# Performance work log

Measured on AMD Instinct MI355X. Metric: run time of the kernel, lower is better.

## Reference

```python
"""Hybrid decoder layer: macaron half-step SwiGLU FFN, then parallel head groups
(causal multi-scale pooling mixer | S5 diagonal complex state-space mixer) fed by one
combined input projection and merged by concatenation into one output projection,
then a second half-step SwiGLU FFN, then a final RMSNorm.

Inputs:  x (BATCH, SEQ, D_MODEL) float32 plus the parameters built in setup_inputs().
Output:  (BATCH, SEQ, D_MODEL).
"""
import math
import jax, jax.numpy as jnp
from jax import lax

D_MODEL = 4096
BATCH = 8
SEQ = 2048
DEPTH = 1

MIX_WIDTH = D_MODEL
POOL_WIDTH = MIX_WIDTH // 2
SSM_WIDTH = MIX_WIDTH - POOL_WIDTH
POOL_WINDOWS = (2, 4, 8, 16)
POOL_GROUPS = len(POOL_WINDOWS)
POOL_GROUP_WIDTH = POOL_WIDTH // POOL_GROUPS
SSM_GROUP_CH = 16
SSM_GROUPS = SSM_WIDTH // SSM_GROUP_CH
SSM_STATE = 64
D_FF = ((8 * D_MODEL // 3 + 255) // 256) * 256
DT_MIN = 1e-3
DT_MAX = 1e-1
NORM_EPS = 1e-6


def rms_norm(x, g):
    xf = x.astype(jnp.float32)
    y = xf * lax.rsqrt(jnp.mean(xf * xf, axis=-1, keepdims=True) + NORM_EPS)
    return (y * g.astype(jnp.float32)).astype(x.dtype)


def swiglu_ffn(h, w_gate, w_up, w_down):
    return (jax.nn.silu(h @ w_gate) * (h @ w_up)) @ w_down


def causal_multiscale_pool(z, w_pool, pool_scale):
    """PoolFormer mixer, causal: per channel group g, trailing mean over POOL_WINDOWS[g]
    positions (cumulative-sum form, count excludes padding) minus the token itself,
    then a per-group linear map and a per-channel scale. z: (B, S, POOL_WIDTH)."""
    b, s, _ = z.shape
    zf = z.astype(jnp.float32).reshape(b, s, POOL_GROUPS, POOL_GROUP_WIDTH)
    cs = jnp.cumsum(zf, axis=1)
    t = jnp.arange(s)
    diffs = []
    for g, w in enumerate(POOL_WINDOWS):
        c = cs[:, :, g]
        lagged = jnp.pad(c[:, : s - w], ((0, 0), (w, 0), (0, 0)))
        cnt = jnp.minimum(t + 1, w).astype(jnp.float32)[None, :, None]
        diffs.append((c - lagged) / cnt - zf[:, :, g])
    d = jnp.stack(diffs, axis=2).astype(z.dtype)
    out = jnp.einsum("bsgc,gcd->bsgd", d, w_pool).reshape(b, s, POOL_WIDTH)
    return out * pool_scale


def _ssm_combine(e1, e2):
    a1, b1 = e1
    a2, b2 = e2
    return a1 * a2, a2 * b1 + b2


def s5_mixer(z, lam_re, lam_im, log_dt, b_re, b_im, c_re, c_im, d_skip, w_glu, b_glu):
    """S5 layer: SSM_GROUPS groups of 16 channels, each driving one 64-dim complex
    diagonal state (MIMO), ZOH discretisation with per-group step, parallel scan over
    positions, y = Re(C x) + D u, then GELU and a sigmoid-gated GLU. z: (B,S,SSM_WIDTH)."""
    b, s, _ = z.shape
    u = z.astype(jnp.float32).reshape(b, s, SSM_GROUPS, SSM_GROUP_CH)
    lam = lax.complex(lam_re.astype(jnp.float32), lam_im.astype(jnp.float32))
    dt = jnp.exp(log_dt.astype(jnp.float32))[:, None]
    lam_bar = jnp.exp(lam * dt)
    b_mat = lax.complex(b_re.astype(jnp.float32), b_im.astype(jnp.float32))
    b_bar = ((lam_bar - 1.0) / lam)[:, :, None] * b_mat
    c_mat = lax.complex(c_re.astype(jnp.float32), c_im.astype(jnp.float32))
    bu = jnp.einsum("bsgh,gph->bsgp", u.astype(jnp.complex64), b_bar)
    a = jnp.broadcast_to(lam_bar, bu.shape)
    _, states = lax.associative_scan(_ssm_combine, (a, bu), axis=1)
    y = jnp.einsum("ghp,bsgp->bsgh", c_mat, states).real
    y = y + d_skip.astype(jnp.float32).reshape(SSM_GROUPS, SSM_GROUP_CH) * u
    y = jax.nn.gelu(y.reshape(b, s, SSM_WIDTH)).astype(z.dtype)
    return y * jax.nn.sigmoid(y @ w_glu + b_glu)


def setup_inputs(seed: int = 0) -> dict:
    key = jax.random.key(seed)
    ks = jax.random.split(key, 32)
    f32 = jnp.float32
    nrm = lambda k, shape, scale: jax.random.normal(k, shape, f32) * scale
    gain = lambda k, n: 1.0 + 0.02 * jax.random.normal(k, (n,), f32)
    n_idx = jnp.arange(SSM_STATE, dtype=f32)[None, :]
    return {
        "x": jax.random.normal(ks[0], (BATCH, SEQ, D_MODEL), f32),
        "ffn1_norm": gain(ks[1], D_MODEL),
        "ffn1_gate": nrm(ks[2], (D_MODEL, D_FF), D_MODEL ** -0.5),
        "ffn1_up": nrm(ks[3], (D_MODEL, D_FF), D_MODEL ** -0.5),
        "ffn1_down": nrm(ks[4], (D_FF, D_MODEL), D_FF ** -0.5),
        "mix_norm": gain(ks[5], D_MODEL),
        "w_in": nrm(ks[6], (D_MODEL, MIX_WIDTH), D_MODEL ** -0.5),
        "w_pool": nrm(ks[7], (POOL_GROUPS, POOL_GROUP_WIDTH, POOL_GROUP_WIDTH), POOL_GROUP_WIDTH ** -0.5),
        "pool_scale": gain(ks[8], POOL_WIDTH),
        "lam_re": -0.5 + 0.01 * jax.random.normal(ks[9], (SSM_GROUPS, SSM_STATE), f32),
        "lam_im": math.pi * n_idx + 0.01 * jax.random.normal(ks[10], (SSM_GROUPS, SSM_STATE), f32),
        "log_dt": jax.random.uniform(ks[11], (SSM_GROUPS,), f32, math.log(DT_MIN), math.log(DT_MAX)),
        "b_re": nrm(ks[12], (SSM_GROUPS, SSM_STATE, SSM_GROUP_CH), (2.0 * SSM_GROUP_CH) ** -0.5),
        "b_im": nrm(ks[13], (SSM_GROUPS, SSM_STATE, SSM_GROUP_CH), (2.0 * SSM_GROUP_CH) ** -0.5),
        "c_re": nrm(ks[14], (SSM_GROUPS, SSM_GROUP_CH, SSM_STATE), (2.0 * SSM_STATE) ** -0.5),
        "c_im": nrm(ks[15], (SSM_GROUPS, SSM_GROUP_CH, SSM_STATE), (2.0 * SSM_STATE) ** -0.5),
        "d_skip": jax.random.normal(ks[16], (SSM_WIDTH,), f32),
        "w_glu": nrm(ks[17], (SSM_WIDTH, SSM_WIDTH), SSM_WIDTH ** -0.5),
        "b_glu": nrm(ks[18], (SSM_WIDTH,), 0.01),
        "pool_out_norm": gain(ks[19], POOL_WIDTH),
        "ssm_out_norm": gain(ks[20], SSM_WIDTH),
        "w_out": nrm(ks[21], (MIX_WIDTH, D_MODEL), MIX_WIDTH ** -0.5),
        "ffn2_norm": gain(ks[22], D_MODEL),
        "ffn2_gate": nrm(ks[23], (D_MODEL, D_FF), D_MODEL ** -0.5),
        "ffn2_up": nrm(ks[24], (D_MODEL, D_FF), D_MODEL ** -0.5),
        "ffn2_down": nrm(ks[25], (D_FF, D_MODEL), D_FF ** -0.5),
        "final_norm": gain(ks[26], D_MODEL),
    }


def reference(x, ffn1_norm, ffn1_gate, ffn1_up, ffn1_down, mix_norm, w_in, w_pool, pool_scale,
              lam_re, lam_im, log_dt, b_re, b_im, c_re, c_im, d_skip, w_glu, b_glu,
              pool_out_norm, ssm_out_norm, w_out, ffn2_norm, ffn2_gate, ffn2_up, ffn2_down,
              final_norm):
    h = x
    for _ in range(DEPTH):
        h = h + 0.5 * swiglu_ffn(rms_norm(h, ffn1_norm), ffn1_gate, ffn1_up, ffn1_down)
        z = rms_norm(h, mix_norm) @ w_in
        z_pool = z[..., :POOL_WIDTH]
        z_ssm = z[..., POOL_WIDTH:]
        y_pool = causal_multiscale_pool(z_pool, w_pool, pool_scale)
        y_ssm = s5_mixer(z_ssm, lam_re, lam_im, log_dt, b_re, b_im, c_re, c_im,
                         d_skip, w_glu, b_glu)
        merged = jnp.concatenate(
            [rms_norm(y_pool, pool_out_norm), rms_norm(y_ssm, ssm_out_norm)], axis=-1)
        h = h + merged @ w_out
        h = h + 0.5 * swiglu_ffn(rms_norm(h, ffn2_norm), ffn2_gate, ffn2_up, ffn2_down)
    return rms_norm(h, final_norm)
```

## Files before the change

kernel.hip:

```cpp
#include <hip/hip_runtime.h>
#include <cstdio>
#include <cstdint>

#define LAS __attribute__((address_space(3)))
#define GAS __attribute__((address_space(1)))
typedef unsigned short bf16_t;
typedef short bf16x8 __attribute__((ext_vector_type(8)));
typedef float f32x4 __attribute__((ext_vector_type(4)));
typedef float f32x2 __attribute__((ext_vector_type(2)));
typedef unsigned u32x4 __attribute__((ext_vector_type(4)));
typedef unsigned u32x2 __attribute__((ext_vector_type(2)));

#ifndef MK_N_LAUNCHES
#define MK_N_LAUNCHES 1
#endif
#ifndef PG8_SP2
#define PG8_SP2 true
#endif
#ifndef PG8_ALIGN
#define PG8_ALIGN true
#endif
#ifndef EPI_TWICE
#define EPI_TWICE 0
#endif
#ifndef DUP_MFMA
#define DUP_MFMA 0
#endif
#ifndef PG8_SPLIT
#define PG8_SPLIT 0
#endif
#ifndef FP8_SCALE_ARG
#define FP8_SCALE_ARG 0
#endif
#ifndef MMA_NM
#define MMA_NM 1
#endif
#ifndef MMA_PIN
#define MMA_PIN 1
#endif

constexpr int BATCH = 8, SEQ = 2048, D = 4096, M = BATCH * SEQ, FF = 11008;
constexpr int PW = 2048, SW = 2048, PGW = 512;
constexpr int SG = 128, SH = 16, SP = 64;
constexpr int CL = 64, CR = M / CL;
constexpr int AK = CL * SH + 2 * SP;
constexpr float NORM_EPS = 1e-6f;

constexpr size_t MiB = 1u << 20;
constexpr size_t WS_CTL = 0, CTL_ZERO_BYTES = 65536;
constexpr size_t WS_WGU1 = 1 * MiB, WS_WD1 = 173 * MiB, WS_WGU2 = 259 * MiB, WS_WD2 = 431 * MiB;
constexpr size_t WS_WIN = 517 * MiB, WS_WOUT = 549 * MiB, WS_WGLU = 581 * MiB, WS_WPOOL = 589 * MiB;
constexpr size_t WS_KL = 591 * MiB;
constexpr size_t WS_WC = 599 * MiB;
constexpr size_t WS_WS = 631 * MiB;
constexpr size_t WS_LP = 663 * MiB;
constexpr size_t WS_XN = 664 * MiB;
constexpr size_t WS_H = 792 * MiB;
constexpr size_t WS_ZPOOL = 792 * MiB;
constexpr size_t WS_AS5 = 856 * MiB;
constexpr size_t WS_DPOOL = 928 * MiB;
constexpr size_t WS_Y = 992 * MiB;
constexpr size_t WS_YPOOL = 1056 * MiB;
constexpr size_t WS_YSSM = WS_ZPOOL;
constexpr size_t WS_X2Q = 88 * MiB;
constexpr size_t WS_X2Q_OLD = 968 * MiB;
constexpr size_t WS_X1 = 1136 * MiB;
constexpr size_t WS_X2 = 1264 * MiB;
constexpr size_t WS_PS = 1392 * MiB;
constexpr size_t WS_PS2 = 1394 * MiB;
constexpr size_t WS_WINP = 1396 * MiB;
constexpr size_t WS_END = 1412 * MiB;
static_assert(WS_H + (size_t)M * FF * 2 <= WS_X1 && WS_YPOOL + (size_t)M * PW * 2 <= WS_H + (size_t)M * FF * 2, "ws map");
constexpr int CW_TMO = 0, CW_CODE = 1, CW_BAR = 4096;

constexpr int RING_OFF = 0, RING_BYTES = 131072;
constexpr int LDSCTL_OFF = RING_BYTES, MISC_OFF = LDSCTL_OFF + 320;
constexpr int LDS_BYTES = 147456;
constexpr int EPI_LDS_OFF = RING_BYTES + 1024;
constexpr int NWAVES = 8;

#define RLX_AGENT __ATOMIC_RELAXED, __HIP_MEMORY_SCOPE_AGENT
#define LDS_WAIT() asm volatile("s_waitcnt lgkmcnt(0)" ::: "memory")
#define VM_WAIT() asm volatile("s_waitcnt vmcnt(0)" ::: "memory")
#ifndef F16
#define F16 1
#endif
typedef _Float16 f16x2 __attribute__((ext_vector_type(2)));
typedef _Float16 f16x8 __attribute__((ext_vector_type(8)));
__device__ __forceinline__ unsigned cvt_pk_truebf16(float lo, float hi) { unsigned r; asm volatile("v_cvt_pk_bf16_f32 %0, %1, %2" : "=v"(r) : "v"(lo), "v"(hi)); return r; }
#ifndef DOWN1_BF16
#define DOWN1_BF16 1
#endif
#if F16
__device__ __forceinline__ unsigned cvt_pk_bf16(float lo, float hi) { return __builtin_bit_cast(unsigned, __builtin_convertvector((f32x2){lo, hi}, f16x2)); }
__device__ __forceinline__ unsigned f2bf(float f) { return (unsigned)__builtin_bit_cast(unsigned short, (_Float16)f); }
__device__ __forceinline__ unsigned pk2(float lo, float hi) { return cvt_pk_bf16(lo, hi); }
__device__ __forceinline__ float bf_lo(unsigned w) { return (float)__builtin_bit_cast(f16x2, w).x; }
__device__ __forceinline__ float bf_hi(unsigned w) { return (float)__builtin_bit_cast(f16x2, w).y; }
#else
__device__ __forceinline__ unsigned cvt_pk_bf16(float lo, float hi) { unsigned r; asm volatile("v_cvt_pk_bf16_f32 %0, %1, %2" : "=v"(r) : "v"(lo), "v"(hi)); return r; }
__device__ __forceinline__ unsigned f2bf(float f) { unsigned u = __builtin_bit_cast(unsigned, f); return (u + 0x7fffu + ((u >> 16) & 1u)) >> 16; }
__device__ __forceinline__ unsigned pk2(float lo, float hi) { return f2bf(lo) | (f2bf(hi) << 16); }
__device__ __forceinline__ float bf_lo(unsigned w) { return __builtin_bit_cast(float, w << 16); }
__device__ __forceinline__ float bf_hi(unsigned w) { return __builtin_bit_cast(float, w & 0xffff0000u); }
#endif
#ifndef EMU_FP8
#define EMU_FP8 0
#endif
#ifndef INT8_GU1
#define INT8_GU1 1
#endif
#ifndef INT8_GU2
#define INT8_GU2 2
#endif
#ifndef FP8_DOWN2
#define FP8_DOWN2 1
#endif
__device__ __forceinline__ float q8(float x) { unsigned u = __builtin_bit_cast(unsigned, x); u += 0x7FFFFu + ((u >> 20) & 1u); u &= 0xFFF00000u; return __builtin_bit_cast(float, u); }
__device__ __forceinline__ float clamp448(float x) { return __builtin_fminf(__builtin_fmaxf(x, -448.f), 448.f); }
__device__ __forceinline__ unsigned pk4_fp8(float a, float b, float c, float d) { int r = 0; r = __builtin_amdgcn_cvt_pk_fp8_f32(clamp448(a), clamp448(b), r, false); r = __builtin_amdgcn_cvt_pk_fp8_f32(clamp448(c), clamp448(d), r, true); return (unsigned)r; }
static_assert(INT8_GU1 == 1 && INT8_GU2 == 2, "WS_X2Q placement assumes int8 FFN1 gate/up weights and a 64 MiB int8 h2");
constexpr float H8_SCALE = 8.0f, W8_SCALE = 4096.0f;
constexpr float AQ1_SCALE = 31.75f;
constexpr float AQ_SCALE = 21.96f, WQ_SCALE = 2032.0f;
__device__ __forceinline__ unsigned pk4_i8(float a, float b, float c, float d) { const int ia = (int)__builtin_rintf(__builtin_fminf(__builtin_fmaxf(a, -127.f), 127.f)), ib = (int)__builtin_rintf(__builtin_fminf(__builtin_fmaxf(b, -127.f), 127.f)), ic = (int)__builtin_rintf(__builtin_fminf(__builtin_fmaxf(c, -127.f), 127.f)), id = (int)__builtin_rintf(__builtin_fminf(__builtin_fmaxf(d, -127.f), 127.f));
    return ((unsigned)ia & 0xffu) | (((unsigned)ib & 0xffu) << 8) | (((unsigned)ic & 0xffu) << 16) | ((unsigned)id << 24); }
__device__ __forceinline__ float qint8(float x) { return __builtin_rintf(__builtin_fminf(__builtin_fmaxf(x, -127.f), 127.f)); }
__device__ __forceinline__ float fast_sigmoid(float x) { return __builtin_amdgcn_rcpf(1.0f + __builtin_amdgcn_exp2f(-1.4426950408889634f * x)); }
__device__ __forceinline__ float silu_f(float x) { return x * fast_sigmoid(x); }
__device__ __forceinline__ float gelu_tanh_f(float x) { const float z = 0.7978845608028654f * (x + 0.044715f * x * x * x); return x * fast_sigmoid(2.0f * z); }
__device__ __forceinline__ float wave_sum(float v) {
#pragma unroll
    for (int o = 1; o < 64; o <<= 1) v += __shfl_xor(v, o);
    return v;
}

namespace pg8 {
constexpr int BM = 256, BK = 64, HALF = 128, HTB = HALF * BK * 2, STAGE_BYTES = 8 * HTB, NXCD = 8, WGM = 8;
__host__ __device__ __forceinline__ int lds_byte(int r, int c) { const int st = (r >> 4) * 2 + (c >> 5), rr = r & 15, cc = c & 31, ob = rr * 64 + cc * 2; return st * 1024 + (ob ^ (((ob >> 9) & 1) << 5)); }
__host__ __device__ __forceinline__ void stage_rc(int b, int& R, int& C) { const int st = b / 1024, sb = b % 1024, swz = sb ^ (((sb >> 9) & 1) << 5); R = (st >> 1) * 16 + swz / 64; C = (st & 1) * 32 + (swz % 64) / 2; }
__host__ __device__ __forceinline__ int perm32(int rho) { const int n = rho >> 4, i = rho & 15; return 8 * (i >> 2) + 4 * n + (i & 3); }

struct Unit { int pm, pn, g; };

struct TileOrder {
    int nM, nN, nwg, G, c, wgm;
    __device__ __forceinline__ void init(int Mr, int Nc, int G_, int c_, int wgm_) { nM = Mr / BM; nN = Nc / BM; nwg = nM * nN; G = G_; c = c_; wgm = wgm_; }
    __device__ __forceinline__ bool next(int i, Unit& u) const {
        const long L = (long)i * G + c; if (L >= nwg) return false;
        int wgid = (int)L; { const int q = nwg / NXCD, r = nwg % NXCD, xcd = wgid % NXCD, off = wgid / NXCD; wgid = (xcd < r ? xcd * (q + 1) : r * (q + 1) + (xcd - r) * q) + off; }
        const int nig = wgm * nN, gid = wgid / nig, fm = gid * wgm, gsz = (nM - fm) < wgm ? (nM - fm) : wgm;
        u.pm = fm + ((wgid % nig) % gsz); u.pn = (wgid % nig) / gsz; u.g = 0; return true;
    }
};

struct PlainGemm {
    static constexpr bool TWOSEG = false, KSKIP = false;
    int tmid = -1;
    const char* A; const char* Bt; int lda, ldb; int nt; long kstepA, kstepB, hstepA, hstepB; TileOrder ord;
    __device__ __forceinline__ void init(const void* A_, const void* Bt_, int Mr, int Nc, int K, int lda_, int ldb_, int G, int c, int wgm = WGM) {
        A = (const char*)A_; Bt = (const char*)Bt_; lda = lda_; ldb = ldb_; nt = K / BK; kstepA = kstepB = BK * 2; hstepA = (long)HALF * lda * 2; hstepB = (long)HALF * ldb * 2; ord.init(Mr, Nc, G, c, wgm); }
    __device__ __forceinline__ void init_tiledA(const void* A_, const void* Bt_, int Mr, int Nc, int K, int ldb_, int G, int c, int wgm) {
        init(A_, Bt_, Mr, Nc, K, 64, ldb_, G, c, wgm); kstepA = (long)Mr * 64 * 2; hstepA = (long)HALF * 64 * 2; }
    __device__ __forceinline__ void init_tiledAB(const void* A_, const void* Bt_, int Mr, int Nc, int K, int G, int c, int wgm) {
        init(A_, Bt_, Mr, Nc, K, 64, 64, G, c, wgm); kstepA = (long)Mr * 64 * 2; hstepA = (long)HALF * 64 * 2; kstepB = (long)Nc * 64 * 2; hstepB = (long)HALF * 64 * 2; }
    __device__ __forceinline__ void reverse_k() { A += (long)(nt - 1) * kstepA; Bt += (long)(nt - 1) * kstepB; kstepA = -kstepA; kstepB = -kstepB; }
    __device__ __forceinline__ bool next(int i, Unit& u) const { return ord.next(i, u); }
    __device__ __forceinline__ const char* a_base(const Unit& u) const { return A + (size_t)u.pm * 2 * hstepA; }
    __device__ __forceinline__ const char* b_base(const Unit& u) const { return Bt + (size_t)u.pn * 2 * hstepB; }
    __device__ __forceinline__ unsigned voffA(int R, int C) const { return (unsigned)(R * lda + C) * 2u; }
    __device__ __forceinline__ unsigned voffB(int R, int C) const { return (unsigned)(R * ldb + C) * 2u; }
    int ks; long kstepB2, hstepB2;
    __device__ __forceinline__ const char* b_base2(const Unit&) const { return Bt; }
    __device__ __forceinline__ unsigned voffB2(int, int) const { return 0u; }
};
struct PoolGemm {
    static constexpr int tmid = -1;
    static constexpr bool TWOSEG = false, KSKIP = false;
    const char* A; const char* Bt; int nt; long kstepA, kstepB, hstepA, hstepB; int G, c;
    __device__ __forceinline__ void init(const void* A_, const void* Bt_, int G_, int c_) { A = (const char*)A_; Bt = (const char*)Bt_; nt = PGW / BK; kstepA = kstepB = BK * 2; hstepA = (long)HALF * PW * 2; hstepB = (long)HALF * PGW * 2; G = G_; c = c_; }
    __device__ __forceinline__ bool next(int i, Unit& u) const { const int L = i * G + c; if (L >= 512) return false; u.pm = L >> 3; u.g = (L >> 1) & 3; u.pn = L & 1; return true; }
    __device__ __forceinline__ const char* a_base(const Unit& u) const { return A + ((size_t)u.pm * BM * PW + (size_t)u.g * PGW) * 2; }
    __device__ __forceinline__ const char* b_base(const Unit& u) const { return Bt + ((size_t)u.g * PGW * PGW + (size_t)u.pn * BM * PGW) * 2; }
    __device__ __forceinline__ unsigned voffA(int R, int C) const { return (unsigned)(R * PW + C) * 2u; }
    __device__ __forceinline__ unsigned voffB(int R, int C) const { return (unsigned)(R * PGW + C) * 2u; }
    int ks; long kstepB2, hstepB2;
    __device__ __forceinline__ const char* b_base2(const Unit&) const { return Bt; }
    __device__ __forceinline__ unsigned voffB2(int, int) const { return 0u; }
};
struct CombGemm {
    static constexpr bool TWOSEG = false, KSKIP = false; static constexpr int tmid = -1;
    const char* A; const char* Bt; int nt; long kstepA, kstepB, hstepA, hstepB; int G, c;
    __device__ __forceinline__ void init(const void* A_, const void* Bt_, int G_, int c_) { A = (const char*)A_; Bt = (const char*)Bt_; nt = PGW / BK; kstepA = kstepB = BK * 2; hstepA = (long)HALF * PGW * 2; hstepB = (long)HALF * PW * 2; G = G_; c = c_; }
    __device__ __forceinline__ bool next(int i, Unit& u) const { const int L = i * G + c; if (c < 0 || L >= 128) return false; u.g = L >> 5; u.pm = (L >> 4) & 1; u.pn = L & 15; return true; }
    __device__ __forceinline__ const char* a_base(const Unit& u) const { return A + ((size_t)u.g * PGW * PGW + (size_t)u.pm * BM * PGW) * 2; }
    __device__ __forceinline__ const char* b_base(const Unit& u) const { return Bt + ((size_t)u.pn * BM * PW + (size_t)u.g * PGW) * 2; }
    __device__ __forceinline__ unsigned voffA(int R, int C) const { return (unsigned)(R * PGW + C) * 2u; }
    __device__ __forceinline__ unsigned voffB(int R, int C) const { return (unsigned)(R * PW + C) * 2u; }
    int ks; long kstepB2, hstepB2;
    __device__ __forceinline__ const char* b_base2(const Unit&) const { return Bt; }
    __device__ __forceinline__ unsigned voffB2(int, int) const { return 0u; }
};
struct S5CarryGemm {
    static constexpr int tmid = -1;
    static constexpr bool TWOSEG = false, KSKIP = false;
    const char* A; const char* Bt; int nt; long kstepA, kstepB, hstepA, hstepB; int G, c;
    __device__ __forceinline__ void init(const void* A_, const void* Bt_, int G_, int c_) { A = (const char*)A_; Bt = (const char*)Bt_; nt = (CL * SH) / BK; kstepA = kstepB = BK * 2; hstepA = (long)HALF * AK * 2; hstepB = 0; G = G_; c = c_; }
    __device__ __forceinline__ bool next(int i, Unit& u) const { const int L = i * G + c; if (L >= SG) return false; u.pm = 0; u.pn = 0; u.g = L; return true; }
    __device__ __forceinline__ const char* a_base(const Unit& u) const { return A + (size_t)u.g * CR * AK * 2; }
    __device__ __forceinline__ const char* b_base(const Unit& u) const { return Bt + (size_t)u.g * 128 * 1024 * 2; }
    __device__ __forceinline__ unsigned voffA(int R, int C) const { return (unsigned)(R * AK + C) * 2u; }
    __device__ __forceinline__ unsigned voffB(int R, int C) const { return (unsigned)(R * 1024 + C) * 2u; }
    int ks; long kstepB2, hstepB2;
    __device__ __forceinline__ const char* b_base2(const Unit&) const { return Bt; }
    __device__ __forceinline__ unsigned voffB2(int, int) const { return 0u; }
};
#ifndef S5_KSKIP
#define S5_KSKIP 1
#endif
struct S5OutGemm {
    static constexpr int tmid = -1;
    static constexpr bool TWOSEG = true, KSKIP = S5_KSKIP != 0;
    __device__ __forceinline__ int ks_of(const Unit& u) const { return 4 * (u.pn + 1); }
    const char* A; const char* KLt; const char* WCt; int nt; long kstepA, kstepB, hstepA, hstepB; int ks; long kstepB2, hstepB2; int G, c;
    __device__ __forceinline__ void init(const void* A_, const void* KL_, const void* WC_, int G_, int c_) { A = (const char*)A_; KLt = (const char*)KL_; WCt = (const char*)WC_; nt = AK / BK; kstepA = BK * 2; hstepA = (long)HALF * AK * 2;
        kstepB = -2048; hstepB = 4096; ks = (CL * SH) / BK; kstepB2 = BK * 2; hstepB2 = (long)HALF * 128 * 2; G = G_; c = c_; }
    __device__ __forceinline__ bool next(int i, Unit& u) const { const int L = i * G + c; if (L >= SG * 4) return false; u.pm = 0; u.g = L >> 2; u.pn = (KSKIP && (i & 1)) ? 3 - (L & 3) : (L & 3); return true; }
    __device__ __forceinline__ const char* a_base(const Unit& u) const { return A + (size_t)u.g * CR * AK * 2; }
    __device__ __forceinline__ const char* b_base(const Unit& u) const { return KLt + (size_t)u.g * 65536 + (size_t)(16 * u.pn + 60) * 512; }
    __device__ __forceinline__ const char* b_base2(const Unit& u) const { return WCt + ((size_t)u.g * 1024 * 128 + (size_t)u.pn * BM * 128) * 2; }
    __device__ __forceinline__ unsigned voffA(int R, int C) const { return (unsigned)(R * AK + C) * 2u; }
    __device__ __forceinline__ unsigned voffB(int R, int C) const { return (unsigned)((((R >> 4) - (C >> 4) + 3) * 256) + (R & 15) * 16 + (C & 15)) * 2u; }
    __device__ __forceinline__ unsigned voffB2(int R, int C) const { return (unsigned)(R * 128 + C) * 2u; }
};

typedef f32x4 Acc[2][2][4][2];
#ifndef WIDE8
#define WIDE8 1
#endif
#ifndef WT_EPI
#define WT_EPI 1
#endif
#if WT_EPI
__device__ __forceinline__ void st16_wt(const void* base, unsigned byte_off, u32x4 v) { __builtin_amdgcn_raw_buffer_store_b128(v, __builtin_amdgcn_make_buffer_rsrc((void*)base, 0, 0x7fffffff, 0x00020000), (int)byte_off, 0, 16); }
#define ST16(base, byte_off, v) st16_wt((base), (unsigned)(byte_off), (v))
#else
#define ST16(base, byte_off, v) (*(u32x4*)((unsigned char*)(base) + (size_t)(unsigned)(byte_off)) = (v))
#endif
#ifndef XP_EPI
#define XP_EPI 1
#endif
constexpr int XP_OFF = EPI_LDS_OFF + 6144;
static_assert(XP_OFF + 8192 <= LDS_BYTES, "lds map");
__device__ __forceinline__ u32x4 xp_to_rows(LAS unsigned char* slot, int fr, int fq, int lane, u32x4 w) { *(LAS u32x4*)(slot + (fr * 4 + fq) * 16) = w; return *(const LAS u32x4*)(slot + lane * 16); }
__device__ __forceinline__ u32x4 xp_to_frag(LAS unsigned char* slot, int fr, int fq, int lane, u32x4 w) { *(LAS u32x4*)(slot + lane * 16) = w; return *(const LAS u32x4*)(slot + (fr * 4 + fq) * 16); }

__device__ __forceinline__ void row_rstd8(const float* ps, int pm, int pm0, int wr, int fr, int fq, LAS unsigned char* lds, float (&rs)[8]);
#ifndef H_TILED
#define H_TILED 1
#endif
#ifndef POOL_PREMUL
#define POOL_PREMUL 1
#endif
#ifndef DOWN_REVK
#define DOWN_REVK 0
#endif
#ifndef WD_TILED
#define WD_TILED 1
#endif
__device__ __forceinline__ f32x4 swg4(f32x4 g, f32x4 u, float c1, float c2) {
    const f32x4 t = g * c1;
    f32x4 e; e[0] = __builtin_amdgcn_exp2f(t[0]); e[1] = __builtin_amdgcn_exp2f(t[1]); e[2] = __builtin_amdgcn_exp2f(t[2]); e[3] = __builtin_amdgcn_exp2f(t[3]);
    const f32x4 d = e + 1.0f;
    f32x4 rc; rc[0] = __builtin_amdgcn_rcpf(d[0]); rc[1] = __builtin_amdgcn_rcpf(d[1]); rc[2] = __builtin_amdgcn_rcpf(d[2]); rc[3] = __builtin_amdgcn_rcpf(d[3]);
    return ((g * u) * c2) * rc;
}
template <bool RSTD, bool F8OUT = false, bool INTACC = false, bool HBF16 = false> struct EpiSwiGLU {
    static constexpr bool PERM = true, AFTER_DRAIN = false, IDEMPOTENT = true;
    bf16_t* H; const float* ps; int pm0; float qs;
    __device__ __forceinline__ void operator()(const Acc& acc, const Unit& u, int wr, int wc, int fr, int fq, LAS unsigned char* lds, int tid) const {
        const int row0 = u.pm * BM + wr * 64 + fr, col0 = u.pn * HALF + wc * 32 + 8 * fq;
        const int lane = tid & 63, rowT = u.pm * BM + wr * 64 + (lane >> 2), colT = u.pn * HALF + wc * 32 + 8 * (lane & 3); LAS unsigned char* const xslot = lds + XP_OFF + (wr * 4 + wc) * 1024; (void)rowT; (void)colT; (void)xslot;
        float rs[8]; u32x2 w8prev = {0u, 0u}; (void)w8prev;
        if constexpr (RSTD) row_rstd8(ps, u.pm, pm0, wr, fr, fq, lds, rs);
#pragma unroll
        for (int ai = 0; ai < 2; ++ai)
#pragma unroll
            for (int m = 0; m < 4; ++m) {
                f32x4 g0 = acc[ai][0][m][0], g1 = acc[ai][0][m][1], u0 = acc[ai][1][m][0], u1 = acc[ai][1][m][1];
                if constexpr (INTACC) {
                    typedef int i32x4v __attribute__((ext_vector_type(4)));
                    g0 = __builtin_convertvector(__builtin_bit_cast(i32x4v, g0), f32x4); g1 = __builtin_convertvector(__builtin_bit_cast(i32x4v, g1), f32x4);
                    u0 = __builtin_convertvector(__builtin_bit_cast(i32x4v, u0), f32x4); u1 = __builtin_convertvector(__builtin_bit_cast(i32x4v, u1), f32x4); }
                const float r = RSTD ? rs[ai * 4 + m] * qs : (INTACC ? qs : 1.0f);
                const float c1 = -1.4426950408889634f * r, c2 = r * r * (F8OUT ? H8_SCALE : 1.0f);
#define SWG(gv, uv) (((gv) * (uv)) * c2 * __builtin_amdgcn_rcpf(1.0f + __builtin_amdgcn_exp2f((gv) * c1)))
#define HQ(x) ((EMU_FP8 && RSTD) ? q8(x) : (x))
#define PK16(a, b) (HBF16 ? cvt_pk_truebf16(a, b) : cvt_pk_bf16(a, b))
                u32x4 w;
                const f32x4 o0 = swg4(g0, u0, c1, c2), o1 = swg4(g1, u1, c1, c2);
                if constexpr (!F8OUT) {
                w.x = PK16(HQ(o0[0]), HQ(o0[1])); w.y = PK16(HQ(o0[2]), HQ(o0[3]));
                w.z = PK16(HQ(o1[0]), HQ(o1[1])); w.w = PK16(HQ(o1[2]), HQ(o1[3])); }
#undef PK16
#undef HQ
                if constexpr (F8OUT) {
                    u32x2 w8; w8.x = pk4_fp8(o0[0], o0[1], o0[2], o0[3]); w8.y = pk4_fp8(o1[0], o1[1], o1[2], o1[3]);
#if WIDE8
                    if ((m & 1) == 0) { w8prev = w8; continue; }
                    const u32x2 sx = __builtin_amdgcn_permlane16_swap(w8prev.x, w8.x, false, false), sy = __builtin_amdgcn_permlane16_swap(w8prev.y, w8.y, false, false);
                    const u32x4 w16 = {sx.x, sy.x, sx.y, sy.y}; const int rst = row0 + ai * HALF + (m - 1 + (fq & 1)) * 16, cst = col0 & ~8;
                    *(u32x4*)((unsigned char*)H + ((size_t)(cst >> 7) * M + rst) * 128 + (cst & 127)) = w16; continue; }
#else
                    *(u32x2*)((unsigned char*)H + ((size_t)(col0 >> 7) * M + (row0 + ai * HALF + m * 16)) * 128 + (col0 & 127)) = w8; continue; }
#endif
#if H_TILED
                if (XP_EPI) ST16(H, (((unsigned)(colT >> 6) * M + (rowT + ai * HALF + m * 16)) * 64 + (colT & 63)) * 2u, xp_to_rows(xslot, fr, fq, lane, w));
                else ST16(H, (((unsigned)(col0 >> 6) * M + (row0 + ai * HALF + m * 16)) * 64 + (col0 & 63)) * 2u, w); }
#else
                *(u32x4*)(H + (size_t)(row0 + ai * HALF + m * 16) * FF + col0) = w; }
#endif
#undef SWG
    }
};
struct EpiResF32 {
    static constexpr bool PERM = false, AFTER_DRAIN = false, IDEMPOTENT = false;
    const float* base; float* out; float alpha;
    __device__ __forceinline__ void operator()(const Acc& acc, const Unit& u, int wr, int wc, int fr, int fq, LAS unsigned char* lds, int tid) const {
        const int row0 = u.pm * BM + wr * 64 + fr, col0 = u.pn * BM + wc * 32 + 4 * fq;
#pragma unroll
        for (int ai = 0; ai < 2; ++ai)
#pragma unroll
            for (int m = 0; m < 4; ++m) { const size_t off = (size_t)(row0 + ai * HALF + m * 16) * D + col0;
#pragma unroll
                for (int bj = 0; bj < 2; ++bj)
#pragma unroll
                    for (int n = 0; n < 2; ++n) { const f32x4 b = *(const f32x4*)(base + off + bj * HALF + n * 16); *(f32x4*)(out + off + bj * HALF + n * 16) = b + acc[ai][bj][m][n] * alpha; } }
    }
};
__device__ __forceinline__ void row_rstd8(const float* ps, int pm, int pm0, int wr, int fr, int fq, LAS unsigned char* lds, float (&rs)[8]) {
    if (pm == pm0) {
        const LAS float* RS = (const LAS float*)(lds + EPI_LDS_OFF + 4096);
#pragma unroll
        for (int ai = 0; ai < 2; ++ai)
#pragma unroll
            for (int m = 0; m < 4; ++m) rs[ai * 4 + m] = RS[ai * HALF + wr * 64 + m * 16 + fr];
        return; }
    f32x4 p[8];
#pragma unroll
    for (int ai = 0; ai < 2; ++ai)
#pragma unroll
        for (int m = 0; m < 4; ++m) p[ai * 4 + m] = *(const f32x4*)(ps + (size_t)(pm * BM + ai * HALF + wr * 64 + m * 16 + fr) * 16 + 4 * fq);
#pragma unroll
    for (int i = 0; i < 8; ++i) { float t = (p[i].x + p[i].y) + (p[i].z + p[i].w); t += __shfl_xor(t, 16); t += __shfl_xor(t, 32); rs[i] = 1.0f / sqrtf(t * (1.f / D) + NORM_EPS); }
}
template <bool BASE_F32, int QOUT = 0, bool ROWSC = false> struct EpiResNorm {
    static constexpr bool PERM = true, AFTER_DRAIN = false, IDEMPOTENT = false;
    const void* base; float alpha; bf16_t* xb; float* ps; void* xq;
    __device__ __forceinline__ void operator()(const Acc& acc, const Unit& u, int wr, int wc, int fr, int fq, LAS unsigned char* lds, int tid) const {
        const int row0 = u.pm * BM + wr * 64 + fr, col0 = u.pn * BM + wc * 32 + 8 * fq;
        const int lane = tid & 63, rowT = XP_EPI ? u.pm * BM + wr * 64 + (lane >> 2) : row0, colT = XP_EPI ? u.pn * BM + wc * 32 + 8 * (lane & 3) : col0; LAS unsigned char* const xslot = lds + XP_OFF + (wr * 4 + wc) * 1024;
        LAS float* P = (LAS float*)(lds + EPI_LDS_OFF);
#pragma unroll
        for (int ai = 0; ai < 2; ++ai)
#pragma unroll
            for (int mp = 0; mp < 2; ++mp) {
                f32x4 bv[2][2][2]; u32x4 bq[2][2]; (void)bq; u32x2 qprev[2] = {{0u, 0u}, {0u, 0u}}; (void)qprev;
#pragma unroll
                for (int mm = 0; mm < 2; ++mm) { const size_t off = (size_t)(rowT + ai * HALF + (2 * mp + mm) * 16) * D + colT;
#pragma unroll
                    for (int bj = 0; bj < 2; ++bj) {
                        if constexpr (BASE_F32) { bv[mm][bj][0] = *(const f32x4*)((const float*)base + off + bj * HALF); bv[mm][bj][1] = *(const f32x4*)((const float*)base + off + bj * HALF + 4); }
                        else { bq[mm][bj] = *(const u32x4*)((const bf16_t*)base + off + bj * HALF); } } }
#pragma unroll
                for (int mm = 0; mm < 2; ++mm) {
#pragma unroll
                    for (int bj = 0; bj < 2; ++bj) {
                        if constexpr (BASE_F32) { if (XP_EPI) { bv[mm][bj][0] = __builtin_bit_cast(f32x4, xp_to_frag(xslot, fr, fq, lane, __builtin_bit_cast(u32x4, bv[mm][bj][0]))); bv[mm][bj][1] = __builtin_bit_cast(f32x4, xp_to_frag(xslot, fr, fq, lane, __builtin_bit_cast(u32x4, bv[mm][bj][1]))); } }
                        else { const u32x4 q = XP_EPI ? xp_to_frag(xslot, fr, fq, lane, bq[mm][bj]) : bq[mm][bj];
                            bv[mm][bj][0] = (f32x4){bf_lo(q.x), bf_hi(q.x), bf_lo(q.y), bf_hi(q.y)}; bv[mm][bj][1] = (f32x4){bf_lo(q.z), bf_hi(q.z), bf_lo(q.w), bf_hi(q.w)}; } } }
#pragma unroll
                for (int mm = 0; mm < 2; ++mm) { const int m = 2 * mp + mm; const size_t off = (size_t)(row0 + ai * HALF + m * 16) * D + col0, offT = (size_t)(rowT + ai * HALF + m * 16) * D + colT; float ss = 0.f;
#pragma unroll
                    for (int bj = 0; bj < 2; ++bj) {
                        float al = alpha; if constexpr (ROWSC) al *= ((const LAS float*)(lds + EPI_LDS_OFF + 4096))[ai * HALF + wr * 64 + m * 16 + fr];
                        const f32x4 h0 = bv[mm][bj][0] + acc[ai][bj][m][0] * al, h1 = bv[mm][bj][1] + acc[ai][bj][m][1] * al;
                        ss += (h0[0] * h0[0] + h0[1] * h0[1]) + (h0[2] * h0[2] + h0[3] * h0[3]) + (h1[0] * h1[0] + h1[1] * h1[1]) + (h1[2] * h1[2] + h1[3] * h1[3]);
                        u32x4 w; w.x = cvt_pk_bf16(h0[0], h0[1]); w.y = cvt_pk_bf16(h0[2], h0[3]); w.z = cvt_pk_bf16(h1[0], h1[1]); w.w = cvt_pk_bf16(h1[2], h1[3]);
                        ST16(xb, (unsigned)(offT + bj * HALF) * 2u, XP_EPI ? xp_to_rows(xslot, fr, fq, lane, w) : w);
                        if constexpr (QOUT == 1) { u32x4 q; q.x = cvt_pk_bf16(qint8(h0[0] * AQ_SCALE), qint8(h0[1] * AQ_SCALE)); q.y = cvt_pk_bf16(qint8(h0[2] * AQ_SCALE), qint8(h0[3] * AQ_SCALE));
                            q.z = cvt_pk_bf16(qint8(h1[0] * AQ_SCALE), qint8(h1[1] * AQ_SCALE)); q.w = cvt_pk_bf16(qint8(h1[2] * AQ_SCALE), qint8(h1[3] * AQ_SCALE));
                            *(u32x4*)((bf16_t*)xq + off + bj * HALF) = q; }
                        if constexpr (QOUT == 2) { u32x2 q; q.x = pk4_i8(h0[0] * AQ_SCALE, h0[1] * AQ_SCALE, h0[2] * AQ_SCALE, h0[3] * AQ_SCALE); q.y = pk4_i8(h1[0] * AQ_SCALE, h1[1] * AQ_SCALE, h1[2] * AQ_SCALE, h1[3] * AQ_SCALE);
#if WIDE8
                            if (mm == 0) qprev[bj] = q;
                            else { const u32x2 sx = __builtin_amdgcn_permlane16_swap(qprev[bj].x, q.x, false, false), sy = __builtin_amdgcn_permlane16_swap(qprev[bj].y, q.y, false, false);
                                const u32x4 q16 = {sx.x, sy.x, sx.y, sy.y}; const size_t ost = (size_t)(row0 + ai * HALF + (2 * mp + (fq & 1)) * 16) * D + (col0 & ~8);
                                *(u32x4*)((unsigned char*)xq + ost + bj * HALF) = q16; } } }
#else
                            *(u32x2*)((unsigned char*)xq + off + bj * HALF) = q; } }
#endif
                    ss += __shfl_xor(ss, 16); ss += __shfl_xor(ss, 32);
                    if (fq == 0) P[(ai * HALF + wr * 64 + m * 16 + fr) * 4 + wc] = ss; } }
        LDS_WAIT(); __builtin_amdgcn_s_barrier(); asm volatile("" ::: "memory");
        if (tid < BM) { const f32x4 q = *(const LAS f32x4*)(P + tid * 4); ps[(size_t)(u.pm * BM + tid) * 16 + u.pn] = (q.x + q.y) + (q.z + q.w); }
    }
};
__device__ __forceinline__ void rstd_table(const float* ps, int pm, LAS unsigned char* lds, int tid) {
    if (pm >= 0 && tid < BM) { const f32x4* p = (const f32x4*)(ps + (size_t)(pm * BM + tid) * 16); const f32x4 a = p[0], b = p[1], c = p[2], d = p[3];
        const float t = (((a.x + a.y) + (a.z + a.w)) + ((b.x + b.y) + (b.z + b.w))) + (((c.x + c.y) + (c.z + c.w)) + ((d.x + d.y) + (d.z + d.w)));
        ((LAS float*)(lds + EPI_LDS_OFF + 4096))[tid] = 1.0f / sqrtf(t * (1.f / D) + NORM_EPS); }
    __syncthreads();
}
__device__ __forceinline__ void rstd2_table(const float* ps2, int pm, LAS unsigned char* lds, int tid) {
    if (pm >= 0 && tid < BM) { const f32x4* p = (const f32x4*)(ps2 + (size_t)(pm * BM + tid) * 16); const f32x4 a = p[0], b = p[1], c = p[2], d = p[3];
        const float tp = ((a.x + a.y) + (a.z + a.w)) + ((b.x + b.y) + (b.z + b.w)), ts = ((c.x + c.y) + (c.z + c.w)) + ((d.x + d.y) + (d.z + d.w));
        const float rp = 1.0f / sqrtf(tp * (1.f / PW) + NORM_EPS), rs = 1.0f / sqrtf(ts * (1.f / SW) + NORM_EPS);
        ((LAS float*)(lds + EPI_LDS_OFF + 4096))[tid] = rs; ((LAS float*)(lds + EPI_LDS_OFF + 5120))[tid] = rp / rs; }
    __syncthreads();
}
struct EpiZ {
    static constexpr bool PERM = true, AFTER_DRAIN = false, IDEMPOTENT = false;
    bf16_t* zpool; bf16_t* as5; const float* ps; int pm0;
    __device__ __forceinline__ void operator()(const Acc& acc, const Unit& u, int wr, int wc, int fr, int fq, LAS unsigned char* lds, int tid) const {
        const int row0 = u.pm * BM + wr * 64 + fr;
        float rs[8]; row_rstd8(ps, u.pm, pm0, wr, fr, fq, lds, rs);
#pragma unroll
        for (int ai = 0; ai < 2; ++ai)
#pragma unroll
            for (int m = 0; m < 4; ++m) { const int row = row0 + ai * HALF + m * 16;
#pragma unroll
                for (int bj = 0; bj < 2; ++bj) { const f32x4 v0 = acc[ai][bj][m][0] * rs[ai * 4 + m], v1 = acc[ai][bj][m][1] * rs[ai * 4 + m];
                    u32x4 w; w.x = cvt_pk_bf16(v0[0], v0[1]); w.y = cvt_pk_bf16(v0[2], v0[3]); w.z = cvt_pk_bf16(v1[0], v1[1]); w.w = cvt_pk_bf16(v1[2], v1[3]);
                    const int col = u.pn * BM + bj * HALF + wc * 32 + 8 * fq;
                    if (u.pn < 8) ST16(zpool, ((unsigned)row * PW + col) * 2u, w);
                    else { const int cs = col - PW, g = cs >> 4, h0 = cs & 15; ST16(as5, (unsigned)((g * CR + (row >> 6)) * AK + (row & 63) * SH + h0) * 2u, w); } } }
    }
};
__device__ __forceinline__ void tile_row_ss(float (&ss8)[8], float* ps, int pm, int slot, int wr, int wc, int fr, int fq, LAS unsigned char* lds, int tid) {
    LAS float* P = (LAS float*)(lds + EPI_LDS_OFF);
#pragma unroll
    for (int i = 0; i < 8; ++i) { float t = ss8[i]; t += __shfl_xor(t, 16); t += __shfl_xor(t, 32); if (fq == 0) P[((i >> 2) * HALF + wr * 64 + (i & 3) * 16 + fr) * 4 + wc] = t; }
    LDS_WAIT(); __builtin_amdgcn_s_barrier(); asm volatile("" ::: "memory");
    if (tid < BM) { const f32x4 q = *(const LAS f32x4*)(P + tid * 4); ps[(size_t)(pm * BM + tid) * 16 + slot] = (q.x + q.y) + (q.z + q.w); }
}
struct EpiPool {
    static constexpr bool PERM = true, AFTER_DRAIN = false, IDEMPOTENT = false;
    bf16_t* O; const float* scale; float* ps2;
    __device__ __forceinline__ void operator()(const Acc& acc, const Unit& u, int wr, int wc, int fr, int fq, LAS unsigned char* lds, int tid) const {
        const int row0 = u.pm * BM + wr * 64 + fr, col0 = u.g * PGW + u.pn * BM + wc * 32 + 8 * fq;
        f32x4 sv[2][2];
#pragma unroll
        for (int bj = 0; bj < 2; ++bj)
#pragma unroll
            for (int n = 0; n < 2; ++n) sv[bj][n] = *(const f32x4*)(scale + col0 + bj * HALF + 4 * n);
        float ss8[8];
#pragma unroll
        for (int ai = 0; ai < 2; ++ai)
#pragma unroll
            for (int m = 0; m < 4; ++m) { bf16_t* rowp = O + (size_t)(row0 + ai * HALF + m * 16) * D + col0; float ss = 0.f;
#pragma unroll
                for (int bj = 0; bj < 2; ++bj) { const f32x4 v0 = acc[ai][bj][m][0] * sv[bj][0], v1 = acc[ai][bj][m][1] * sv[bj][1];
                    ss += (v0[0] * v0[0] + v0[1] * v0[1]) + (v0[2] * v0[2] + v0[3] * v0[3]) + (v1[0] * v1[0] + v1[1] * v1[1]) + (v1[2] * v1[2] + v1[3] * v1[3]);
                    u32x4 w; w.x = cvt_pk_bf16(v0[0], v0[1]); w.y = cvt_pk_bf16(v0[2], v0[3]); w.z = cvt_pk_bf16(v1[0], v1[1]); w.w = cvt_pk_bf16(v1[2], v1[3]);
                    *(u32x4*)(rowp + bj * HALF) = w; }
                ss8[ai * 4 + m] = ss; }
        tile_row_ss(ss8, ps2, u.pm, u.g * 2 + u.pn, wr, wc, fr, fq, lds, tid);
    }
};
struct EpiComb {
    static constexpr bool PERM = true, AFTER_DRAIN = false, IDEMPOTENT = false;
    bf16_t* O; const float* gain;
    __device__ __forceinline__ void operator()(const Acc& acc, const Unit& u, int wr, int wc, int fr, int fq, LAS unsigned char* lds, int tid) const {
        const int row0 = u.g * PGW + u.pm * BM + wr * 64 + fr, col0 = u.pn * BM + wc * 32 + 8 * fq;
        f32x4 gv[2][2];
#pragma unroll
        for (int bj = 0; bj < 2; ++bj)
#pragma unroll
            for (int n = 0; n < 2; ++n) gv[bj][n] = *(const f32x4*)(gain + col0 + bj * HALF + 4 * n);
#pragma unroll
        for (int ai = 0; ai < 2; ++ai)
#pragma unroll
            for (int m = 0; m < 4; ++m) { bf16_t* rowp = O + (size_t)(row0 + ai * HALF + m * 16) * D + col0;
#pragma unroll
                for (int bj = 0; bj < 2; ++bj) { const f32x4 v0 = acc[ai][bj][m][0] * gv[bj][0], v1 = acc[ai][bj][m][1] * gv[bj][1];
                    u32x4 w; w.x = cvt_pk_bf16(v0[0], v0[1]); w.y = cvt_pk_bf16(v0[2], v0[3]); w.z = cvt_pk_bf16(v1[0], v1[1]); w.w = cvt_pk_bf16(v1[2], v1[3]);
                    *(u32x4*)(rowp + bj * HALF) = w; } }
    }
};
struct EpiS5Y {
    static constexpr bool PERM = true, AFTER_DRAIN = false, IDEMPOTENT = false;
    bf16_t* Y;
    __device__ __forceinline__ void operator()(const Acc& acc, const Unit& u, int wr, int wc, int fr, int fq, LAS unsigned char* lds, int tid) const {
        const int cr0 = wr * 64 + fr, h0 = 8 * (fq & 1);
#pragma unroll
        for (int ai = 0; ai < 2; ++ai)
#pragma unroll
            for (int m = 0; m < 4; ++m) { const int cr = cr0 + ai * HALF + m * 16;
#pragma unroll
                for (int bj = 0; bj < 2; ++bj) { const f32x4 v0 = acc[ai][bj][m][0], v1 = acc[ai][bj][m][1];
                    u32x4 w; w.x = cvt_pk_bf16(gelu_tanh_f(v0[0]), gelu_tanh_f(v0[1])); w.y = cvt_pk_bf16(gelu_tanh_f(v0[2]), gelu_tanh_f(v0[3]));
                    w.z = cvt_pk_bf16(gelu_tanh_f(v1[0]), gelu_tanh_f(v1[1])); w.w = cvt_pk_bf16(gelu_tanh_f(v1[2]), gelu_tanh_f(v1[3]));
                    const int j = u.pn * 16 + bj * 8 + wc * 2 + (fq >> 1);
                    ST16(Y, ((unsigned)(cr * CL + j) * SW + u.g * SH + h0) * 2u, w); } }
    }
};
struct EpiGLU {
    static constexpr bool PERM = true, AFTER_DRAIN = false, IDEMPOTENT = false;
    const bf16_t* Y; bf16_t* O; const float* bias; float* ps2;
    __device__ __forceinline__ void operator()(const Acc& acc, const Unit& u, int wr, int wc, int fr, int fq, LAS unsigned char* lds, int tid) const {
        const int row0 = u.pm * BM + wr * 64 + fr, col0 = u.pn * BM + wc * 32 + 8 * fq;
        f32x4 bv[2][2];
#pragma unroll
        for (int bj = 0; bj < 2; ++bj)
#pragma unroll
            for (int n = 0; n < 2; ++n) bv[bj][n] = *(const f32x4*)(bias + col0 + bj * HALF + 4 * n);
        float ss8[8];
#pragma unroll
        for (int ai = 0; ai < 2; ++ai)
#pragma unroll
            for (int m = 0; m < 4; ++m) { const int row = row0 + ai * HALF + m * 16; float ss = 0.f;
#pragma unroll
                for (int bj = 0; bj < 2; ++bj) { const f32x4 v0 = acc[ai][bj][m][0] + bv[bj][0], v1 = acc[ai][bj][m][1] + bv[bj][1];
                    const u32x4 yv = *(const u32x4*)(Y + (size_t)row * SW + col0 + bj * HALF);
                    float o[8]; o[0] = bf_lo(yv.x) * fast_sigmoid(v0[0]); o[1] = bf_hi(yv.x) * fast_sigmoid(v0[1]); o[2] = bf_lo(yv.y) * fast_sigmoid(v0[2]); o[3] = bf_hi(yv.y) * fast_sigmoid(v0[3]);
                    o[4] = bf_lo(yv.z) * fast_sigmoid(v1[0]); o[5] = bf_hi(yv.z) * fast_sigmoid(v1[1]); o[6] = bf_lo(yv.w) * fast_sigmoid(v1[2]); o[7] = bf_hi(yv.w) * fast_sigmoid(v1[3]);
                    ss += (o[0] * o[0] + o[1] * o[1]) + (o[2] * o[2] + o[3] * o[3]) + (o[4] * o[4] + o[5] * o[5]) + (o[6] * o[6] + o[7] * o[7]);
                    u32x4 w; w.x = cvt_pk_bf16(o[0], o[1]); w.y = cvt_pk_bf16(o[2], o[3]); w.z = cvt_pk_bf16(o[4], o[5]); w.w = cvt_pk_bf16(o[6], o[7]);
                    ST16(O, ((unsigned)row * D + SW + col0 + bj * HALF) * 2u, w); }
                ss8[ai * 4 + m] = ss; }
        tile_row_ss(ss8, ps2, u.pm, 8 + u.pn, wr, wc, fr, fq, lds, tid);
    }
};
struct EpiCarry {
    static constexpr bool PERM = false, AFTER_DRAIN = true, IDEMPOTENT = false;
    bf16_t* as5; const float* lp;
    __device__ __forceinline__ void fused(const Acc& acc, const Unit& u, int wr, int wc, int fr, int fq, LAS unsigned char* lds, int wid, int lane) const {
        LAS float* S = (LAS float*)lds;
#pragma unroll
        for (int ai = 0; ai < 2; ++ai)
#pragma unroll
            for (int m = 0; m < 4; ++m) { const int r = ai * HALF + wr * 64 + m * 16 + fr;
#pragma unroll
                for (int n = 0; n < 2; ++n) *(LAS f32x4*)(S + r * 128 + wc * 32 + n * 16 + 4 * fq) = acc[ai][0][m][n]; }
        LDS_WAIT(); __builtin_amdgcn_s_barrier(); asm volatile("" ::: "memory");
        const int b = wid, p = lane;
        const f32x2 L = *(const f32x2*)(lp + ((size_t)u.g * SP + p) * 2);
        float xr = 0.f, xi = 0.f;
        bf16_t* dst = as5 + (size_t)(u.g * CR + b * 32) * AK + CL * SH;
        for (int c = 0; c < 32; ++c) {
            const float sr = S[(b * 32 + c) * 128 + p], si = S[(b * 32 + c) * 128 + 64 + p];
            dst[(size_t)c * AK + p] = (bf16_t)f2bf(xr); dst[(size_t)c * AK + 64 + p] = (bf16_t)f2bf(xi);
            const float nr = L.x * xr - L.y * xi + sr, ni = L.x * xi + L.y * xr + si; xr = nr; xi = ni; }
    }
};

typedef int i32x4 __attribute__((ext_vector_type(4)));
typedef int i32x8 __attribute__((ext_vector_type(8)));
__device__ __forceinline__ i32x8 cat8(bf16x8 a, bf16x8 b) { return __builtin_shufflevector(__builtin_bit_cast(i32x4, a), __builtin_bit_cast(i32x4, b), 0, 1, 2, 3, 4, 5, 6, 7); }
template <class Epi, class Prob, bool ALIGN_EPI, bool SP2, int MODE = 0>
__device__ __forceinline__ void gemm_phase(LAS unsigned char* lds, const Prob& S, const Epi& E) {
    const int tid = threadIdx.x, wid = __builtin_amdgcn_readfirstlane(tid >> 6), lane = tid & 63, wr = wid >> 2, wc = wid & 3, fr = lane & 15, fq = lane >> 4;
    constexpr bool FP8 = (MODE == 1);
    int nt = S.nt, ksu = Prob::TWOSEG ? S.ks : 0; long skipA = 0;
    unsigned voffA0, voffB0, voffB20;
    { int R, C; stage_rc(tid * 16, R, C); const int Rb = Epi::PERM ? ((R & ~31) + perm32(R & 31)) : R;
      voffA0 = S.voffA(R, C); voffB0 = S.voffB(Rb, C); voffB20 = Prob::TWOSEG ? S.voffB2(Rb, C) : 0u; }
    const long dA = (long)S.voffA(64, 0) - (long)S.voffA(0, 0), dB = (long)S.voffB(64, 0) - (long)S.voffB(0, 0), dB2 = Prob::TWOSEG ? ((long)S.voffB2(64, 0) - (long)S.voffB2(0, 0)) : 0;
    const long kstepA = S.kstepA, kstepB = S.kstepB, hstepA = S.hstepA, hstepB = S.hstepB;
    const unsigned ldsw = (unsigned)wid * 1024u;
    const int aoff = lds_byte(wr * 64 + fr, fq * 8), boff = lds_byte(wc * 32 + fr, fq * 8);
#define PG8_SA(b, h) (((b) * 2 + (h)) * HTB)
#define PG8_SB(b, h) ((4 + (b) * 2 + (h)) * HTB)
#define PG8_STAGE(bufoff, gbase, v0, d) do { const unsigned _v0 = (v0); const char* _g0 = (const char*)(gbase); const char* _g1 = _g0 + (d); asm volatile("" : "+s"(_g0), "+s"(_g1)); \
        __builtin_amdgcn_global_load_lds((const unsigned*)(_g0 + _v0), (LAS unsigned*)(lds + (bufoff) + ldsw), 16, 0, 0); \
        __builtin_amdgcn_global_load_lds((const unsigned*)(_g1 + _v0), (LAS unsigned*)(lds + (bufoff) + ldsw + 8192), 16, 0, 0); } while (0)
#define PG8_STA(bufoff, gbase) PG8_STAGE(bufoff, gbase, voffA0, dA)
#define PG8_LDA(dst, b, h) do { _Pragma("unroll") for (int m = 0; m < 4; ++m) { if constexpr (FP8) { dst##8[m].lo = *(const LAS i32x4*)(lds + PG8_SA(b, h) + aoff + m * 2048); dst##8[m].hi = *(const LAS i32x4*)(lds + PG8_SA(b, h) + aoff + m * 2048 + 1024); } \
        else { _Pragma("unroll") for (int k = 0; k < 2; ++k) dst[m][k] = *(const LAS bf16x8*)(lds + PG8_SA(b, h) + aoff + m * 2048 + k * 1024); } } } while (0)
#define PG8_LDB(dst, b, h) do { _Pragma("unroll") for (int n = 0; n < 2; ++n) { if constexpr (FP8) { dst##8[n].lo = *(const LAS i32x4*)(lds + PG8_SB(b, h) + boff + n * 2048); dst##8[n].hi = *(const LAS i32x4*)(lds + PG8_SB(b, h) + boff + n * 2048 + 1024); } \
        else { _Pragma("unroll") for (int k = 0; k < 2; ++k) dst[n][k] = *(const LAS bf16x8*)(lds + PG8_SB(b, h) + boff + n * 2048 + k * 1024); } } } while (0)
#define PG8_MMA(ai, bj, At, Bt) do { __builtin_amdgcn_s_setprio(1); \
        if constexpr (FP8) { _Pragma("unroll") for (int m = 0; m < 4; ++m) _Pragma("unroll") for (int n = 0; n < 2; ++n) \
            acc[ai][bj][m][n] = __builtin_amdgcn_mfma_scale_f32_16x16x128_f8f6f4(Bt##8[n], At##8[m], acc[ai][bj][m][n], 0, 0, 0, FP8_SCALE_ARG, 0, FP8_SCALE_ARG); } \
        else if constexpr (MODE == 2) { _Pragma("unroll") for (int o_ = 0; o_ < 8; ++o_) _Pragma("unroll") for (int k = 0; k < 2; ++k) { const int m = MMA_NM ? (o_ & 3) : (o_ >> 1), n = MMA_NM ? (o_ >> 2) : (o_ & 1); \
            acc[ai][bj][m][n] = __builtin_bit_cast(f32x4, __builtin_amdgcn_mfma_i32_16x16x64_i8(__builtin_bit_cast(i32x4, Bt[n][k]), __builtin_bit_cast(i32x4, At[m][k]), __builtin_bit_cast(i32x4, acc[ai][bj][m][n]), 0, 0, 0)); if (MMA_PIN) __builtin_amdgcn_sched_barrier(0); } } \
        else { _Pragma("unroll") for (int o_ = 0; o_ < 8; ++o_) _Pragma("unroll") for (int k = 0; k < 2; ++k) { const int m = MMA_NM ? (o_ & 3) : (o_ >> 1), n = MMA_NM ? (o_ >> 2) : (o_ & 1); \
            acc[ai][bj][m][n] = (F16 && MODE != 3) ? __builtin_amdgcn_mfma_f32_16x16x32_f16(__builtin_bit_cast(f16x8, Bt[n][k]), __builtin_bit_cast(f16x8, At[m][k]), acc[ai][bj][m][n], 0, 0, 0) \
                                    : __builtin_amdgcn_mfma_f32_16x16x32_bf16(Bt[n][k], At[m][k], acc[ai][bj][m][n], 0, 0, 0); if (MMA_PIN) __builtin_amdgcn_sched_barrier(0); \
            if (DUP_MFMA) dummy[(m * 2 + n) & 3] = __builtin_amdgcn_mfma_f32_16x16x32_bf16(Bt[n][k], At[m][k], dummy[(m * 2 + n) & 3], 0, 0, 0); } } \
        __builtin_amdgcn_s_setprio(0); } while (0)
#define PG8_WAIT_V(n) asm volatile("s_waitcnt vmcnt(" #n ")" ::: "memory")
#define PG8_WAIT_L(n) asm volatile("s_waitcnt lgkmcnt(" #n ")" ::: "memory")
#define PG8_BAR __builtin_amdgcn_s_barrier()
#define PG8_SCHED __builtin_amdgcn_sched_barrier(0)
    Unit cur, nxt; int ui = 0;
    if (!S.next(0, cur)) return;
    f32x4 acc[2][2][4][2];
#pragma unroll
    for (int a = 0; a < 2; ++a)
#pragma unroll
        for (int b = 0; b < 2; ++b)
#pragma unroll
            for (int m = 0; m < 4; ++m)
#pragma unroll
                for (int n = 0; n < 2; ++n) acc[a][b][m][n] = (f32x4){0.f, 0.f, 0.f, 0.f};
    bf16x8 At[4][2], B0[2][2], B1[2][2]; i32x8 At8[4], B08[2], B18[2];
    f32x4 dummy[4] = {{0.f, 0.f, 0.f, 0.f}, {0.f, 0.f, 0.f, 0.f}, {0.f, 0.f, 0.f, 0.f}, {0.f, 0.f, 0.f, 0.f}};
    const char* cA = S.a_base(cur); const char* cB = S.b_base(cur); const char* cB2 = Prob::TWOSEG ? S.b_base2(cur) : cB;
    if constexpr (Prob::KSKIP) { ksu = S.ks_of(cur); nt = ksu + (S.nt - S.ks); skipA = (long)(S.ks - ksu) * S.kstepA; }
    if constexpr (SP2) {
        PG8_STAGE(PG8_SB(0, 0), cB, voffB0, dB); PG8_STAGE(PG8_SB(0, 1), cB + hstepB, voffB0, dB); PG8_STA(PG8_SA(0, 0), cA); PG8_STA(PG8_SA(0, 1), cA + hstepA);
        if (wr == 1) PG8_BAR;
        PG8_WAIT_V(2); PG8_BAR;
        PG8_STAGE(PG8_SB(1, 0), cB + kstepB, voffB0, dB); PG8_STA(PG8_SA(1, 0), cA + kstepA); PG8_STAGE(PG8_SB(1, 1), cB + hstepB + kstepB, voffB0, dB);
        PG8_WAIT_V(6); PG8_BAR;
    } else {
        PG8_STAGE(PG8_SB(0, 0), cB, voffB0, dB); PG8_STA(PG8_SA(0, 0), cA); PG8_STAGE(PG8_SB(0, 1), cB + hstepB, voffB0, dB); PG8_STA(PG8_SA(0, 1), cA + hstepA);
        if (wr == 1) PG8_BAR;
        PG8_WAIT_V(4); PG8_BAR;
        PG8_STAGE(PG8_SB(1, 0), cB + kstepB, voffB0, dB); PG8_STA(PG8_SA(1, 0), cA + kstepA); PG8_STAGE(PG8_SB(1, 1), cB + hstepB + kstepB, voffB0, dB);
        PG8_WAIT_V(6); PG8_BAR;
    }
    for (;;) {
        const bool has_next = S.next(ui + 1, nxt);
        const char* nA = has_next ? S.a_base(nxt) : cA; const char* nB = has_next ? S.b_base(nxt) : cB; const char* nB2 = (Prob::TWOSEG && has_next) ? S.b_base2(nxt) : cB2;
        for (int t = 0; t < nt; t += 2) {
            asm volatile("" : "+v"(voffA0), "+v"(voffB0), "+v"(voffB20));
            if (S.tmid >= 0 && t == S.tmid) {
                const LAS float* RAT = (const LAS float*)(lds + EPI_LDS_OFF + 5120);
#pragma unroll
                for (int ai = 0; ai < 2; ++ai)
#pragma unroll
                    for (int m = 0; m < 4; ++m) { const float r = RAT[ai * HALF + wr * 64 + m * 16 + fr];
#pragma unroll
                        for (int bj = 0; bj < 2; ++bj)
#pragma unroll
                            for (int n = 0; n < 2; ++n) acc[ai][bj][m][n] = acc[ai][bj][m][n] * r; } }
            const bool last = (t == nt - 2);
            const char* a1 = cA + (long)(t + 1) * kstepA + ((Prob::KSKIP && t >= ksu) ? skipA : 0);
            const char* a2; const char* b2; long kb = kstepB, hb = hstepB, db = dB; unsigned vb0 = voffB0;
            if (last) { a2 = nA; b2 = nB; }
            else { a2 = cA + (long)(t + 2) * kstepA + ((Prob::KSKIP && t + 2 >= ksu) ? skipA : 0);
                   if (Prob::TWOSEG && t + 2 >= ksu) { b2 = cB2 + (long)(t + 2 - ksu) * S.kstepB2; kb = S.kstepB2; hb = S.hstepB2; vb0 = voffB20; db = dB2; }
                   else b2 = cB + (long)(t + 2) * kstepB; }
            const char* a3 = a2 + kstepA; const char* b3 = b2 + kb;
            if constexpr (SP2) {
            PG8_LDB(B0, 0, 0); PG8_LDB(B1, 0, 1); PG8_SCHED; PG8_LDA(At, 0, 0); PG8_STA(PG8_SA(1, 1), a1 + hstepA);
            PG8_WAIT_V(8); PG8_WAIT_L(0); PG8_BAR; PG8_MMA(0, 0, At, B0); PG8_MMA(0, 1, At, B1); PG8_BAR; PG8_SCHED;
#if PG8_SPLIT
            PG8_LDA(At, 0, 1); PG8_STAGE(PG8_SB(0, 0), b2, vb0, db);
            PG8_WAIT_V(4); PG8_WAIT_L(0); PG8_BAR; PG8_MMA(1, 0, At, B0); PG8_SCHED; PG8_STAGE(PG8_SB(0, 1), b2 + hb, vb0, db); PG8_SCHED; PG8_MMA(1, 1, At, B1); PG8_SCHED; PG8_STA(PG8_SA(0, 0), a2); PG8_BAR; PG8_SCHED;
#else
            PG8_LDA(At, 0, 1); PG8_STAGE(PG8_SB(0, 0), b2, vb0, db); PG8_STAGE(PG8_SB(0, 1), b2 + hb, vb0, db); PG8_STA(PG8_SA(0, 0), a2);
            PG8_WAIT_V(8); PG8_WAIT_L(0); PG8_BAR; PG8_MMA(1, 0, At, B0); PG8_MMA(1, 1, At, B1); PG8_BAR; PG8_SCHED;
#endif
            PG8_LDB(B0, 1, 0); PG8_LDB(B1, 1, 1); PG8_SCHED; PG8_LDA(At, 1, 0); PG8_STA(PG8_SA(0, 1), a2 + hstepA);
            PG8_WAIT_V(8); PG8_WAIT_L(0); PG8_BAR; PG8_MMA(0, 0, At, B0); PG8_MMA(0, 1, At, B1); PG8_BAR; PG8_SCHED;
#if PG8_SPLIT
            PG8_LDA(At, 1, 1); PG8_STAGE(PG8_SB(1, 0), b3, vb0, db);
            PG8_WAIT_V(4); PG8_WAIT_L(0); PG8_BAR; PG8_MMA(1, 0, At, B0); PG8_SCHED; PG8_STAGE(PG8_SB(1, 1), b3 + hb, vb0, db); PG8_SCHED; PG8_MMA(1, 1, At, B1); PG8_SCHED; PG8_STA(PG8_SA(1, 0), a3); PG8_BAR; PG8_SCHED;
#else
            PG8_LDA(At, 1, 1); PG8_STAGE(PG8_SB(1, 0), b3, vb0, db); PG8_STAGE(PG8_SB(1, 1), b3 + hb, vb0, db); PG8_STA(PG8_SA(1, 0), a3);
            PG8_WAIT_V(8); PG8_WAIT_L(0); PG8_BAR; PG8_MMA(1, 0, At, B0); PG8_MMA(1, 1, At, B1); PG8_BAR; PG8_SCHED;
#endif
            } else {
            PG8_LDB(B0, 0, 0); PG8_SCHED; PG8_LDA(At, 0, 0); PG8_STA(PG8_SA(1, 1), a1 + hstepA);
            PG8_WAIT_L(8); PG8_BAR; PG8_WAIT_L(0); PG8_MMA(0, 0, At, B0); PG8_BAR; PG8_SCHED;
            PG8_LDB(B1, 0, 1); PG8_STAGE(PG8_SB(0, 0), b2, vb0, db);
            PG8_BAR; PG8_WAIT_L(0); PG8_MMA(0, 1, At, B1); PG8_BAR;
            PG8_LDA(At, 0, 1); PG8_STA(PG8_SA(0, 0), a2);
            PG8_BAR; PG8_WAIT_L(0); PG8_MMA(1, 0, At, B0); PG8_BAR; PG8_SCHED;
            PG8_STAGE(PG8_SB(0, 1), b2 + hb, vb0, db);
            PG8_WAIT_V(6); PG8_BAR; PG8_MMA(1, 1, At, B1); PG8_BAR;
            PG8_LDB(B0, 1, 0); PG8_SCHED; PG8_LDA(At, 1, 0); PG8_STA(PG8_SA(0, 1), a2 + hstepA);
            PG8_WAIT_L(8); PG8_BAR; PG8_WAIT_L(0); PG8_MMA(0, 0, At, B0); PG8_BAR; PG8_SCHED;
            PG8_LDB(B1, 1, 1); PG8_STAGE(PG8_SB(1, 0), b3, vb0, db);
            PG8_BAR; PG8_WAIT_L(0); PG8_MMA(0, 1, At, B1); PG8_BAR;
            PG8_LDA(At, 1, 1); PG8_STA(PG8_SA(1, 0), a3);
            PG8_BAR; PG8_WAIT_L(0); PG8_MMA(1, 0, At, B0); PG8_BAR; PG8_SCHED;
            PG8_STAGE(PG8_SB(1, 1), b3 + hb, vb0, db);
            PG8_WAIT_V(6); PG8_BAR; PG8_MMA(1, 1, At, B1); PG8_BAR;
            }
        }
        if constexpr (ALIGN_EPI) { if (wr == 0) PG8_BAR; }
        if constexpr (!Epi::AFTER_DRAIN) {
            int tz = threadIdx.x; asm volatile("" : "+v"(tz)); const int lz = tz & 63;
            E(acc, cur, wr, wc, lz & 15, lz >> 4, lds, tz);
            if (EPI_TWICE && Epi::IDEMPOTENT) E(acc, cur, wr, wc, lz & 15, lz >> 4, lds, tz); }
        if (!has_next) break;
#pragma unroll
        for (int a = 0; a < 2; ++a)
#pragma unroll
            for (int b = 0; b < 2; ++b)
#pragma unroll
                for (int m = 0; m < 4; ++m)
#pragma unroll
                    for (int n = 0; n < 2; ++n) acc[a][b][m][n] = (f32x4){0.f, 0.f, 0.f, 0.f};
        cur = nxt; cA = nA; cB = nB; cB2 = nB2; ++ui;
        if constexpr (Prob::KSKIP) { ksu = S.ks_of(cur); nt = ksu + (S.nt - S.ks); skipA = (long)(S.ks - ksu) * S.kstepA; }
        if constexpr (ALIGN_EPI) { if (wr == 1) PG8_BAR; }
    }
    if (DUP_MFMA) asm volatile("" :: "v"(dummy[0]), "v"(dummy[1]), "v"(dummy[2]), "v"(dummy[3]));
    PG8_WAIT_V(0);
    if constexpr (!ALIGN_EPI) { if (wr == 0) PG8_BAR; }
    PG8_BAR;
    if constexpr (Epi::AFTER_DRAIN) { E.fused(acc, cur, wr, wc, fr, fq, lds, wid, lane); }
#undef PG8_SA
#undef PG8_SB
#undef PG8_STAGE
#undef PG8_STA
#undef PG8_LDA
#undef PG8_LDB
#undef PG8_MMA
#undef PG8_WAIT_V
#undef PG8_WAIT_L
#undef PG8_BAR
#undef PG8_SCHED
}
}

#define XB_TMO      128
#define XB_XCNT(j)  (256  + 64 * (j))
#define XB_XSUB(j)  (1280 + 64 * (j))
#define XB_XGEN(j)  (2304 + 64 * (j))
#define XB_TOP      3328
#define XB_TOPGEN   3392
#define XCD_BAR_WORDS 3456
#define XB_SPIN_CAP (1u << 18)
__device__ __forceinline__ unsigned xb_ld(unsigned* p)              { return __hip_atomic_load(p, __ATOMIC_RELAXED, __HIP_MEMORY_SCOPE_AGENT); }
__device__ __forceinline__ unsigned xb_add(unsigned* p, unsigned v) { return __hip_atomic_fetch_add(p, v, __ATOMIC_RELAXED, __HIP_MEMORY_SCOPE_AGENT); }
__device__ __forceinline__ unsigned xb_xcc_id() { return (unsigned)__builtin_amdgcn_s_getreg((3 << 11) | 20) & 0xFu; }
#define XB_SPIN(cond, bar) do { unsigned _sp = 0; while (cond) { __builtin_amdgcn_s_sleep(1); \
    if ((++_sp & 255u) == 0u) { if (xb_ld(&(bar)[XB_TMO])) break; if (_sp > XB_SPIN_CAP) { atomicAdd(&(bar)[XB_TMO], 1u); break; } } } } while (0)
struct XcdBarrier { unsigned* bar; unsigned x; volatile LAS unsigned* st; };
__device__ __forceinline__ XcdBarrier xcd_barrier_post(unsigned* bar, volatile LAS unsigned* st) {
    XcdBarrier b; b.bar = bar; b.x = xb_xcc_id(); b.st = st;
    if (threadIdx.x == 0) (void)xb_add(&bar[XB_XCNT(b.x)], 1u);
    return b;
}
__device__ __forceinline__ void xcd_barrier_complete(unsigned* bar, unsigned x, unsigned& nloc, unsigned& nx) {
    const unsigned G = gridDim.x * gridDim.y * gridDim.z;
    unsigned sum, cnt, mine, sp = 0u;
    for (;;) {
        sum = 0u; cnt = 0u; mine = 0u;
#pragma unroll
        for (unsigned j = 0; j < 16; ++j) { const unsigned c = xb_ld(&bar[XB_XCNT(j)]); sum += c; cnt += (c > 0u) ? 1u : 0u; mine = (j == x) ? c : mine; }
        if (sum == G) break;
        __builtin_amdgcn_s_sleep(1);
        if ((++sp & 255u) == 0u) { if (xb_ld(&bar[XB_TMO])) break; if (sp > XB_SPIN_CAP) { atomicAdd(&bar[XB_TMO], 1u); break; } }
    }
    nloc = mine > 0u ? mine : 1u; nx = cnt > 0u ? cnt : 1u;
}
__device__ __forceinline__ void xcd_barrier(const XcdBarrier& b) {
    asm volatile("s_waitcnt vmcnt(0)" ::: "memory");
    __syncthreads();
    if (threadIdx.x == 0) {
        unsigned* bar = b.bar;
        __builtin_amdgcn_s_waitcnt(0);
        unsigned nloc = b.st[0], nx = b.st[1];
        if (nloc == 0u) { xcd_barrier_complete(bar, b.x, nloc, nx); b.st[0] = nloc; b.st[1] = nx; }
        const unsigned old = xb_add(&bar[XB_XSUB(b.x)], 1u);
        const unsigned gen = old / nloc;
        if (old + 1u == (gen + 1u) * nloc) {
            __builtin_amdgcn_fence(__ATOMIC_RELEASE, "agent");
            asm volatile("s_waitcnt vmcnt(0)" ::: "memory");
            const unsigned og = xb_add(&bar[XB_TOP], 1u);
            const unsigned tg = og / nx;
            if (og + 1u == (tg + 1u) * nx) xb_add(&bar[XB_TOPGEN], 1u);
            else XB_SPIN(xb_ld(&bar[XB_TOPGEN]) == tg, bar);
            __builtin_amdgcn_fence(__ATOMIC_ACQUIRE, "agent");
            xb_add(&bar[XB_XGEN(b.x)], 1u);
            asm volatile("s_waitcnt vmcnt(0)" ::: "memory");
        } else {
            XB_SPIN(xb_ld(&bar[XB_XGEN(b.x)]) == gen, bar);
            __builtin_amdgcn_fence(__ATOMIC_ACQUIRE, "agent");
            asm volatile("s_waitcnt vmcnt(0)" ::: "memory");
        }
    }
    __syncthreads();
}

enum In { I_X = 0, I_N1, I_G1, I_U1, I_D1, I_MIXN, I_WIN, I_WPOOL, I_PSCALE, I_LRE, I_LIM, I_LOGDT, I_BRE, I_BIM, I_CRE, I_CIM, I_DSKIP, I_WGLU, I_BGLU, I_PON, I_SON, I_WOUT, I_N2, I_G2, I_U2, I_D2, I_FN, N_IN };
struct Args { const float* in[N_IN]; float* out; unsigned char* ws; int ph_lo, ph_hi, li, pad; };
struct Frame {
    LAS unsigned char* lds; volatile LAS unsigned* MISC; unsigned* ctl;
    int tid, lane, wave, vcu, G;
};

#ifndef P0_KFAST
#define P0_KFAST 1
#endif
#define P0_DECODE(item, dim) const int kb = P0_KFAST ? (item) % (dim) : (item) / (dim), nb = P0_KFAST ? (item) / (dim) : (item) % (dim)
#define P0_DIM(K_, N_) (P0_KFAST ? (K_) / 128 : (N_) / 256)
__device__ __forceinline__ void p0_item_load(const float* W, int ld, int item, int nblk, int wave, int lane, f32x4 (&v)[16]) {
    P0_DECODE(item, nblk);
    const float* src = W + (size_t)(128 * kb + 16 * wave) * ld + 256 * nb + 4 * lane;
#pragma unroll
    for (int r = 0; r < 16; ++r) v[r] = __builtin_nontemporal_load((const f32x4*)(src + (size_t)r * ld));
}
typedef const __attribute__((address_space(4))) float* CFP;
__device__ __forceinline__ CFP scalar_gain_ptr(const float* gain, int k0, int wave) { const unsigned long long a = (unsigned long long)(gain + k0 + 16 * wave);
    return (CFP)(((unsigned long long)(unsigned)__builtin_amdgcn_readfirstlane((int)(a >> 32)) << 32) | (unsigned long long)(unsigned)__builtin_amdgcn_readfirstlane((int)(unsigned)a)); }
__device__ __forceinline__ void p0_item_store(const f32x4 (&v)[16], int K, bf16_t* WT, const float* gain, int rs, int ro, int item, int nblk, LAS unsigned* T, int tid, int wave, int lane, int qf = 0) {
    P0_DECODE(item, nblk); const int k0 = 128 * kb, n0 = 256 * nb; const CFP gs = scalar_gain_ptr(gain, k0, wave);
#pragma unroll
    for (int i = 0; i < 8; ++i) { const int kp = 8 * wave + i;
        float ge = 1.f, go = 1.f; if (gain) { ge = gs[2 * i]; go = gs[2 * i + 1]; }
        if (INT8_GU2 == 1 && qf == 2) { ge *= WQ_SCALE; go *= WQ_SCALE; }
#define WQ(x) ((INT8_GU2 == 1 && qf == 2) ? qint8(x) : ((EMU_FP8 && qf == 1) ? q8(x) : (x)))
        if (qf == 4) { u32x4 wb; wb.x = cvt_pk_truebf16(v[2 * i].x * ge, v[2 * i + 1].x * go); wb.y = cvt_pk_truebf16(v[2 * i].y * ge, v[2 * i + 1].y * go); wb.z = cvt_pk_truebf16(v[2 * i].z * ge, v[2 * i + 1].z * go); wb.w = cvt_pk_truebf16(v[2 * i].w * ge, v[2 * i + 1].w * go);
            *(LAS u32x4*)(T + kp * 256 + 4 * (lane ^ ((kp >> 2) & 7))) = wb; continue; }
        u32x4 w; w.x = cvt_pk_bf16(WQ(v[2 * i].x * ge), WQ(v[2 * i + 1].x * go)); w.y = cvt_pk_bf16(WQ(v[2 * i].y * ge), WQ(v[2 * i + 1].y * go)); w.z = cvt_pk_bf16(WQ(v[2 * i].z * ge), WQ(v[2 * i + 1].z * go)); w.w = cvt_pk_bf16(WQ(v[2 * i].w * ge), WQ(v[2 * i + 1].w * go));
#undef WQ
        *(LAS u32x4*)(T + kp * 256 + 4 * (lane ^ ((kp >> 2) & 7))) = w; }
    LDS_WAIT(); __builtin_amdgcn_s_barrier(); asm volatile("" ::: "memory");
    const int q = tid & 15;
#pragma unroll
    for (int j = 0; j < 8; ++j) { const int n = (tid >> 4) + 32 * j; const LAS unsigned* r = T + (4 * q) * 256 + 4 * ((n >> 2) ^ (q & 7)) + (n & 3);
        u32x4 w; w.x = r[0]; w.y = r[256]; w.z = r[512]; w.w = r[768];
        const int ng = n0 + n, drow = (ng >> 7) * rs + (ng & 127) + ro;
        if (rs == 0) *(GAS u32x4*)(WT + ((size_t)((k0 + 8 * q) >> 6) * ro + ng) * 64 + ((k0 + 8 * q) & 63)) = w;
        else *(GAS u32x4*)(WT + (size_t)drow * K + k0 + 8 * q) = w; }
    LDS_WAIT(); __builtin_amdgcn_s_barrier(); asm volatile("" ::: "memory");
}
__device__ __forceinline__ void p0_item_store_fp8(const f32x4 (&v)[16], int K, unsigned char* WT, int item, int nblk, LAS unsigned* T, int tid, int wave, int lane) {
    P0_DECODE(item, nblk); const int k0 = 128 * kb, n0 = 256 * nb;
#pragma unroll
    for (int i = 0; i < 4; ++i) { const int kq = 4 * wave + i;
        u32x4 w; w.x = pk4_fp8(v[4 * i].x * W8_SCALE, v[4 * i + 1].x * W8_SCALE, v[4 * i + 2].x * W8_SCALE, v[4 * i + 3].x * W8_SCALE);
        w.y = pk4_fp8(v[4 * i].y * W8_SCALE, v[4 * i + 1].y * W8_SCALE, v[4 * i + 2].y * W8_SCALE, v[4 * i + 3].y * W8_SCALE);
        w.z = pk4_fp8(v[4 * i].z * W8_SCALE, v[4 * i + 1].z * W8_SCALE, v[4 * i + 2].z * W8_SCALE, v[4 * i + 3].z * W8_SCALE);
        w.w = pk4_fp8(v[4 * i].w * W8_SCALE, v[4 * i + 1].w * W8_SCALE, v[4 * i + 2].w * W8_SCALE, v[4 * i + 3].w * W8_SCALE);
        *(LAS u32x4*)(T + kq * 256 + 4 * (lane ^ ((kq >> 2) & 7))) = w; }
    LDS_WAIT(); __builtin_amdgcn_s_barrier(); asm volatile("" ::: "memory");
    const int q = tid & 7;
#pragma unroll
    for (int j = 0; j < 4; ++j) { const int n = (tid >> 3) + 64 * j; const LAS unsigned* r = T + (4 * q) * 256 + 4 * ((n >> 2) ^ (q & 7)) + (n & 3);
        u32x4 w; w.x = r[0]; w.y = r[256]; w.z = r[512]; w.w = r[768];
        *(GAS u32x4*)(WT + (size_t)(n0 + n) * K + k0 + 16 * q) = w; }
    LDS_WAIT(); __builtin_amdgcn_s_barrier(); asm volatile("" ::: "memory");
}
__device__ __forceinline__ void p0_item_store_i8(const f32x4 (&v)[16], int K, unsigned char* WT, const float* gain, int rs, int ro, int item, int nblk, LAS unsigned* T, int tid, int wave, int lane) {
    P0_DECODE(item, nblk); const int k0 = 128 * kb, n0 = 256 * nb; const CFP gs = scalar_gain_ptr(gain, k0, wave);
#pragma unroll
    for (int i = 0; i < 4; ++i) { const int kq = 4 * wave + i;
        float g0 = WQ_SCALE, g1 = WQ_SCALE, g2 = WQ_SCALE, g3 = WQ_SCALE;
        if (gain) { g0 *= gs[4 * i]; g1 *= gs[4 * i + 1]; g2 *= gs[4 * i + 2]; g3 *= gs[4 * i + 3]; }
        u32x4 w; w.x = pk4_i8(v[4 * i].x * g0, v[4 * i + 1].x * g1, v[4 * i + 2].x * g2, v[4 * i + 3].x * g3);
        w.y = pk4_i8(v[4 * i].y * g0, v[4 * i + 1].y * g1, v[4 * i + 2].y * g2, v[4 * i + 3].y * g3);
        w.z = pk4_i8(v[4 * i].z * g0, v[4 * i + 1].z * g1, v[4 * i + 2].z * g2, v[4 * i + 3].z * g3);
        w.w = pk4_i8(v[4 * i].w * g0, v[4 * i + 1].w * g1, v[4 * i + 2].w * g2, v[4 * i + 3].w * g3);
        *(LAS u32x4*)(T + kq * 256 + 4 * (lane ^ ((kq >> 2) & 7))) = w; }
    LDS_WAIT(); __builtin_amdgcn_s_barrier(); asm volatile("" ::: "memory");
    const int q = tid & 7;
#pragma unroll
    for (int j = 0; j < 4; ++j) { const int n = (tid >> 3) + 64 * j; const LAS unsigned* r = T + (4 * q) * 256 + 4 * ((n >> 2) ^ (q & 7)) + (n & 3);
        u32x4 w; w.x = r[0]; w.y = r[256]; w.z = r[512]; w.w = r[768];
        const int ng = n0 + n, drow = (ng >> 7) * rs + (ng & 127) + ro;
        *(GAS u32x4*)(WT + (size_t)drow * K + k0 + 16 * q) = w; }
    LDS_WAIT(); __builtin_amdgcn_s_barrier(); asm volatile("" ::: "memory");
}
struct TDesc { const float* src; bf16_t* dst; const float* gain; const float* gain2; int K, N, rs, ro, first, pad, ld, pad2; };
constexpr int N_TDESC = 13;

__device__ __forceinline__ void rms_row_to_bf16(const float* xrow, const float* gain, bf16_t* orow, int lane) {
    const GAS f32x4* xr = (const GAS f32x4*)xrow + lane;
    f32x4 v[16]; float s = 0.f;
#pragma unroll
    for (int j = 0; j < 16; ++j) { v[j] = xr[64 * j]; s += (v[j].x * v[j].x + v[j].y * v[j].y) + (v[j].z * v[j].z + v[j].w * v[j].w); }
    const float rstd = 1.0f / sqrtf(wave_sum(s) * (1.f / D) + NORM_EPS);
    const GAS f32x4* gr = (const GAS f32x4*)gain + lane;
    GAS u32x2* o8 = (GAS u32x2*)orow + lane;
#pragma unroll
    for (int j = 0; j < 16; ++j) { const f32x4 g = gr[64 * j]; u32x2 w; w.x = cvt_pk_bf16(v[j].x * rstd * g.x, v[j].y * rstd * g.y); w.y = cvt_pk_bf16(v[j].z * rstd * g.z, v[j].w * rstd * g.w); o8[64 * j] = w; }
}
__device__ __forceinline__ void rms_row_to_i8(const float* xrow, const float* gain, unsigned char* orow, int lane) {
    const GAS f32x4* xr = (const GAS f32x4*)xrow + lane;
    f32x4 v[16]; float s = 0.f;
#pragma unroll
    for (int j = 0; j < 16; ++j) { v[j] = xr[64 * j]; s += (v[j].x * v[j].x + v[j].y * v[j].y) + (v[j].z * v[j].z + v[j].w * v[j].w); }
    const float rstd = AQ1_SCALE / sqrtf(wave_sum(s) * (1.f / D) + NORM_EPS);
    const GAS f32x4* gr = (const GAS f32x4*)gain + lane;
    GAS unsigned* o4 = (GAS unsigned*)orow + lane;
#pragma unroll
    for (int j = 0; j < 16; ++j) { const f32x4 g = gr[64 * j]; o4[64 * j] = pk4_i8(v[j].x * rstd * g.x, v[j].y * rstd * g.y, v[j].z * rstd * g.z, v[j].w * rstd * g.w); }
}
__device__ __forceinline__ void norm_phase_i8(Frame& F, const float* src, const float* gain, unsigned char* dst) {
    const int gw = F.vcu * NWAVES + F.wave, NGW = F.G * NWAVES;
    LAS f32x4* GL = (LAS f32x4*)(F.lds + RING_OFF);
    __syncthreads();
    for (int e = F.tid; e < D / 4; e += NWAVES * 64) GL[e] = ((const f32x4*)gain)[e];
    __syncthreads();
    f32x4 vn[16];
    int m = gw;
    if (m < M) { const GAS f32x4* xr = (const GAS f32x4*)(src + (size_t)m * D) + F.lane;
#pragma unroll
        for (int j = 0; j < 16; ++j) vn[j] = xr[64 * j]; }
#define XN_ROW(m_, more_) do { f32x4 v[16]; \
        _Pragma("unroll") for (int j = 0; j < 16; ++j) v[j] = vn[j]; \
        if (more_) { const GAS f32x4* xr = (const GAS f32x4*)(src + (size_t)((m_) + NGW) * D) + F.lane; \
            _Pragma("unroll") for (int j = 0; j < 16; ++j) vn[j] = xr[64 * j]; } \
        asm volatile("" ::: "memory");        \
        float s = 0.f; \
        _Pragma("unroll") for (int j = 0; j < 16; ++j) s += (v[j].x * v[j].x + v[j].y * v[j].y) + (v[j].z * v[j].z + v[j].w * v[j].w); \
        const float rstd = AQ1_SCALE / sqrtf(wave_sum(s) * (1.f / D) + NORM_EPS); \
        GAS unsigned* o4 = (GAS unsigned*)(dst + (size_t)(m_) * D) + F.lane; \
        _Pragma("unroll") for (int j = 0; j < 16; ++j) { const f32x4 gj = GL[64 * j + F.lane]; o4[64 * j] = pk4_i8(v[j].x * rstd * gj.x, v[j].y * rstd * gj.y, v[j].z * rstd * gj.z, v[j].w * rstd * gj.w); } } while (0)
    constexpr int RPW = M / (256 * NWAVES);
    if (NGW == 256 * NWAVES) {
#pragma unroll
        for (int r = 0; r < RPW; ++r) XN_ROW(gw + r * NGW, r + 1 < RPW);
    } else { for (; m < M; m += NGW) XN_ROW(m, m + NGW < M); }
#undef XN_ROW
}
__device__ __forceinline__ void norm_phase_bf16(Frame& F, const float* src, const float* gain, bf16_t* dst) {
    const int gw = F.vcu * NWAVES + F.wave, NGW = F.G * NWAVES;
    for (int m = gw; m < M; m += NGW) rms_row_to_bf16(src + (size_t)m * D, gain, dst + (size_t)m * D, F.lane);
}
__device__ __forceinline__ void norm_phase_final(Frame& F, const bf16_t* h, const float* ps, const float* gain, float* out) {
    const int gw = F.vcu * NWAVES + F.wave, NGW = F.G * NWAVES;
    int tz = threadIdx.x; asm volatile("" : "+v"(tz)); const int ln = tz & 63;
    LAS f32x4* GL = (LAS f32x4*)(F.lds + RING_OFF);
    __syncthreads();
    for (int e = tz; e < D / 4; e += NWAVES * 64) GL[e] = ((const f32x4*)gain)[e];
    __syncthreads();
    u32x4 vn[8]; float pvn = 0.f;
    if (gw < M) { const GAS u32x4* hr = (const GAS u32x4*)(h + (size_t)gw * D) + ln;
#pragma unroll
        for (int j = 0; j < 8; ++j) vn[j] = hr[64 * j];
        pvn = (ln < 16) ? ps[(size_t)gw * 16 + ln] : 0.f; }
#define FN_ROW(m_, more_) do { \
        u32x4 v[8]; const float pv = pvn; \
        _Pragma("unroll") for (int j = 0; j < 8; ++j) v[j] = vn[j]; \
        if (more_) { const GAS u32x4* hr = (const GAS u32x4*)(h + (size_t)((m_) + NGW) * D) + ln; \
            _Pragma("unroll") for (int j = 0; j < 8; ++j) vn[j] = hr[64 * j]; \
            pvn = (ln < 16) ? ps[(size_t)((m_) + NGW) * 16 + ln] : 0.f; } \
        asm volatile("" ::: "memory");        \
        const float rstd = 1.0f / sqrtf(wave_sum(pv) * (1.f / D) + NORM_EPS); \
        GAS f32x4* o = (GAS f32x4*)(out + (size_t)(m_) * D) + 2 * ln; \
        _Pragma("unroll") for (int j = 0; j < 8; ++j) { const f32x4 ga = GL[(64 * j + ln) * 2], gb = GL[(64 * j + ln) * 2 + 1]; \
            o[128 * j] = (f32x4){bf_lo(v[j].x) * rstd * ga.x, bf_hi(v[j].x) * rstd * ga.y, bf_lo(v[j].y) * rstd * ga.z, bf_hi(v[j].y) * rstd * ga.w}; \
            o[128 * j + 1] = (f32x4){bf_lo(v[j].z) * rstd * gb.x, bf_hi(v[j].z) * rstd * gb.y, bf_lo(v[j].w) * rstd * gb.z, bf_hi(v[j].w) * rstd * gb.w}; } } while (0)
    constexpr int RPW = M / (256 * NWAVES);
    if (NGW == 256 * NWAVES) {
#pragma unroll 1
        for (int r0 = 0; r0 < RPW; r0 += 4) {
#pragma unroll
            for (int rr = 0; rr < 4; ++rr) FN_ROW(gw + (r0 + rr) * NGW, r0 + rr + 1 < RPW); }
    } else { for (int m = gw; m < M; m += NGW) FN_ROW(m, m + NGW < M); }
#undef FN_ROW
}
__device__ __forceinline__ void norm_phase_merged(Frame& F, const bf16_t* yp, const bf16_t* ys, const float* gp, const float* gs, bf16_t* dst) {
    const int gw = F.vcu * NWAVES + F.wave, NGW = F.G * NWAVES;
    for (int m = gw; m < M; m += NGW) {
#pragma unroll
        for (int half = 0; half < 2; ++half) {
            const GAS u32x4* src = (const GAS u32x4*)((half ? ys : yp) + (size_t)m * PW) + F.lane; const float* gn = half ? gs : gp;
            u32x4 v[4]; float s = 0.f;
#pragma unroll
            for (int j = 0; j < 4; ++j) { v[j] = src[64 * j];
                const float a0 = bf_lo(v[j].x), a1 = bf_hi(v[j].x), a2 = bf_lo(v[j].y), a3 = bf_hi(v[j].y), a4 = bf_lo(v[j].z), a5 = bf_hi(v[j].z), a6 = bf_lo(v[j].w), a7 = bf_hi(v[j].w);
                s += (a0 * a0 + a1 * a1) + (a2 * a2 + a3 * a3) + (a4 * a4 + a5 * a5) + (a6 * a6 + a7 * a7); }
            const float rstd = 1.0f / sqrtf(wave_sum(s) * (1.f / PW) + NORM_EPS);
            GAS u32x4* o = (GAS u32x4*)(dst + (size_t)m * D + half * PW) + F.lane;
#pragma unroll
            for (int j = 0; j < 4; ++j) { const GAS f32x4* g4 = (const GAS f32x4*)(gn + (64 * j + F.lane) * 8); const f32x4 ga = g4[0], gb = g4[1];
                u32x4 w; w.x = cvt_pk_bf16(bf_lo(v[j].x) * rstd * ga.x, bf_hi(v[j].x) * rstd * ga.y); w.y = cvt_pk_bf16(bf_lo(v[j].y) * rstd * ga.z, bf_hi(v[j].y) * rstd * ga.w);
                w.z = cvt_pk_bf16(bf_lo(v[j].z) * rstd * gb.x, bf_hi(v[j].z) * rstd * gb.y); w.w = cvt_pk_bf16(bf_lo(v[j].w) * rstd * gb.z, bf_hi(v[j].w) * rstd * gb.w);
                o[64 * j] = w; }
        }
    }
}
__device__ __forceinline__ void unpack8(const u32x4 v, float (&f)[8]) { f[0] = bf_lo(v.x); f[1] = bf_hi(v.x); f[2] = bf_lo(v.y); f[3] = bf_hi(v.y); f[4] = bf_lo(v.z); f[5] = bf_hi(v.z); f[6] = bf_lo(v.w); f[7] = bf_hi(v.w); }
__device__ __forceinline__ void pool_diff_phase(Frame& F, const bf16_t* z, bf16_t* d, int first_wg, int n_wg) {
    const int gw = (F.vcu - first_wg) * NWAVES + F.wave, NGW = n_wg * NWAVES;
    if (F.vcu < first_wg || F.vcu >= first_wg + n_wg) return;
    for (int it = gw; it < (M / 32) * 4; it += NGW) {
        const int g = it & 3, run = it >> 2, tok0 = run * 32, t0 = tok0 & (SEQ - 1), w = 2 << g;
        const GAS u32x4* zp = (const GAS u32x4*)(z + (size_t)tok0 * PW + g * PGW) + F.lane;
        GAS u32x4* dp = (GAS u32x4*)(d + (size_t)tok0 * PW + g * PGW) + F.lane;
        float sum[8];
#pragma unroll
        for (int e = 0; e < 8; ++e) sum[e] = 0.f;
        for (int s = 1; s < w; ++s) { if (t0 - s >= 0) { float f[8]; unpack8(zp[-(long)s * (PW / 8)], f);
#pragma unroll
            for (int e = 0; e < 8; ++e) sum[e] += f[e]; } }
        for (int r = 0; r < 32; ++r) {
            const int t = t0 + r; float f[8]; unpack8(zp[(long)r * (PW / 8)], f);
#pragma unroll
            for (int e = 0; e < 8; ++e) sum[e] += f[e];
            const int cnt = (t + 1 < w) ? (t + 1) : w; const float inv = 1.0f / (float)cnt;
            u32x4 o; o.x = cvt_pk_bf16(sum[0] * inv - f[0], sum[1] * inv - f[1]); o.y = cvt_pk_bf16(sum[2] * inv - f[2], sum[3] * inv - f[3]);
            o.z = cvt_pk_bf16(sum[4] * inv - f[4], sum[5] * inv - f[5]); o.w = cvt_pk_bf16(sum[6] * inv - f[6], sum[7] * inv - f[7]);
            dp[(long)r * (PW / 8)] = o;
            if (t - w + 1 >= 0) { float q[8]; unpack8(zp[(long)(r - w + 1) * (PW / 8)], q);
#pragma unroll
                for (int e = 0; e < 8; ++e) sum[e] -= q[e]; }
        }
    }
}

__device__ __forceinline__ void pool_out_phase(Frame& F, const bf16_t* z, bf16_t* ym, const float* scale, float* ps2, int first_wg, int n_wg) {
    const int gw = (F.vcu - first_wg) * NWAVES + F.wave, NGW = n_wg * NWAVES;
    if (F.vcu < first_wg || F.vcu >= first_wg + n_wg) return;
    for (int it = gw; it < (M / 32) * 4; it += NGW) {
        const int g = it & 3, run = it >> 2, tok0 = run * 32, t0 = tok0 & (SEQ - 1), w = 2 << g;
        const GAS u32x4* zp = (const GAS u32x4*)(z + (size_t)tok0 * PW + g * PGW) + F.lane;
        GAS u32x4* yp = (GAS u32x4*)(ym + (size_t)tok0 * D + g * PGW) + F.lane;
        const GAS f32x4* sp = (const GAS f32x4*)(scale + g * PGW + F.lane * 8); const f32x4 sa = sp[0], sb = sp[1];
        const float sc[8] = {sa.x, sa.y, sa.z, sa.w, sb.x, sb.y, sb.z, sb.w};
        float sum[8];
#pragma unroll
        for (int e = 0; e < 8; ++e) sum[e] = 0.f;
        for (int s = 1; s < w; ++s) { if (t0 - s >= 0) { float f[8]; unpack8(zp[-(long)s * (PW / 8)], f);
#pragma unroll
            for (int e = 0; e < 8; ++e) sum[e] += f[e]; } }
        for (int r = 0; r < 32; ++r) {
            const int t = t0 + r; float f[8]; unpack8(zp[(long)r * (PW / 8)], f);
#pragma unroll
            for (int e = 0; e < 8; ++e) sum[e] += f[e];
            const int cnt = (t + 1 < w) ? (t + 1) : w; const float inv = 1.0f / (float)cnt;
            float o[8]; float ss = 0.f;
#pragma unroll
            for (int e = 0; e < 8; ++e) { o[e] = (sum[e] * inv - f[e]) * sc[e]; ss += o[e] * o[e]; }
            u32x4 ov; ov.x = cvt_pk_bf16(o[0], o[1]); ov.y = cvt_pk_bf16(o[2], o[3]); ov.z = cvt_pk_bf16(o[4], o[5]); ov.w = cvt_pk_bf16(o[6], o[7]);
            yp[(long)r * (D / 8)] = ov;
            ss = wave_sum(ss);
            if (F.lane == 0) { ps2[(size_t)(tok0 + r) * 16 + g] = ss; ps2[(size_t)(tok0 + r) * 16 + 4 + g] = 0.f; }
            if (t - w + 1 >= 0) { float q[8]; unpack8(zp[(long)(r - w + 1) * (PW / 8)], q);
#pragma unroll
                for (int e = 0; e < 8; ++e) sum[e] -= q[e]; }
        }
    }
}
constexpr int PST = 65;
__device__ __forceinline__ void s5_tables_group(Frame& F, const Args& a, int g, int part) {
    LAS float* Bre = (LAS float*)(F.lds + RING_OFF);
    LAS float* Bim = Bre + 64 * 16;
    LAS float* Pre = Bim + 64 * 16;
    LAS float* Pim = Pre + 65 * PST;
    LAS float* Cre = Pim + 65 * PST;
    LAS float* Cim = Cre + 16 * PST;
    const int t = F.tid;
    const float dt = expf(a.in[I_LOGDT][g]);
    if (t < 64) {
        const int p = t;
        const float lr = a.in[I_LRE][g * SP + p], li = a.in[I_LIM][g * SP + p];
        const float mag = expf(lr * dt), ang = li * dt;
        const float br = mag * cosf(ang), bi = mag * sinf(ang);
        const float nr = br - 1.0f, ni = bi, den = 1.0f / (lr * lr + li * li);
        const float cr = (nr * lr + ni * li) * den, ci = (ni * lr - nr * li) * den;
        for (int h = 0; h < SH; ++h) { const float xr = a.in[I_BRE][(g * SP + p) * SH + h], xi = a.in[I_BIM][(g * SP + p) * SH + h]; Bre[p * 16 + h] = cr * xr - ci * xi; Bim[p * 16 + h] = cr * xi + ci * xr; }
        float pr = 1.0f, pi = 0.0f;
        for (int k = 0; k <= 64; ++k) { Pre[k * PST + p] = pr; Pim[k * PST + p] = pi; const float qr = pr * br - pi * bi, qi = pr * bi + pi * br; pr = qr; pi = qi; }
        if (part == 0) { float* lp = (float*)(a.ws + WS_LP) + ((size_t)g * SP + p) * 2; lp[0] = Pre[64 * PST + p]; lp[1] = Pim[64 * PST + p]; }
    }
    for (int e = t; e < SH * SP; e += NWAVES * 64) { Cre[(e >> 6) * PST + (e & 63)] = a.in[I_CRE][(size_t)g * SH * SP + e]; Cim[(e >> 6) * PST + (e & 63)] = a.in[I_CIM][(size_t)g * SH * SP + e]; }
    __syncthreads();
    if (part == 0) {
        bf16_t* kl = (bf16_t*)(a.ws + WS_KL) + (size_t)g * 32768;
        for (int ci = t; ci < 64 * 16; ci += NWAVES * 64) {
            const int lag = ci >> 4, hp = ci & 15;
            float acc[16];
#pragma unroll
            for (int h = 0; h < 16; ++h) acc[h] = 0.f;
#pragma unroll 2
            for (int p = 0; p < 64; ++p) {
                const float c1 = Cre[hp * PST + p], c2 = Cim[hp * PST + p], p1 = Pre[lag * PST + p], p2 = Pim[lag * PST + p];
                const float ar = c1 * p1 - c2 * p2, ai = c1 * p2 + c2 * p1;
#pragma unroll
                for (int h4 = 0; h4 < 4; ++h4) { const f32x4 b1 = *(const LAS f32x4*)(Bre + p * 16 + 4 * h4), b2 = *(const LAS f32x4*)(Bim + p * 16 + 4 * h4);
                    acc[4 * h4 + 0] += ar * b1.x - ai * b2.x; acc[4 * h4 + 1] += ar * b1.y - ai * b2.y; acc[4 * h4 + 2] += ar * b1.z - ai * b2.z; acc[4 * h4 + 3] += ar * b1.w - ai * b2.w; }
            }
            if (lag == 0) {
                const float dsk = a.in[I_DSKIP][g * SH + hp];
#pragma unroll
                for (int h = 0; h < 16; ++h) acc[h] += (h == hp) ? dsk : 0.f;
            }
            u32x4 w0, w1; w0.x = pk2(acc[0], acc[1]); w0.y = pk2(acc[2], acc[3]); w0.z = pk2(acc[4], acc[5]); w0.w = pk2(acc[6], acc[7]);
            w1.x = pk2(acc[8], acc[9]); w1.y = pk2(acc[10], acc[11]); w1.z = pk2(acc[12], acc[13]); w1.w = pk2(acc[14], acc[15]);
            GAS u32x4* o = (GAS u32x4*)(kl + (lag + 63) * 256 + hp * 16); o[0] = w0; o[1] = w1;
        }
        const u32x4 zz = {0u, 0u, 0u, 0u};
        for (int e = t; e < 63 * 32; e += NWAVES * 64) ((GAS u32x4*)kl)[e] = zz;
        for (int e = t; e < 32; e += NWAVES * 64) ((GAS u32x4*)(kl + 127 * 256))[e] = zz;
    }
    if (part == 1) {
        bf16_t* wcp = (bf16_t*)(a.ws + WS_WC) + (size_t)g * 1024 * 128;
        for (int e8 = t; e8 < 1024 * 16; e8 += NWAVES * 64) { const int q0 = (e8 & 15) * 8, n = e8 >> 4, j = n >> 4, hp = n & 15, p0 = q0 & 63; const bool im = q0 >= 64;
            float v[8];
#pragma unroll
            for (int x = 0; x < 8; ++x) { const float c1 = Cre[hp * PST + p0 + x], c2 = Cim[hp * PST + p0 + x], p1 = Pre[(j + 1) * PST + p0 + x], p2 = Pim[(j + 1) * PST + p0 + x];
                v[x] = im ? -(c1 * p2 + c2 * p1) : (c1 * p1 - c2 * p2); }
            u32x4 w; w.x = pk2(v[0], v[1]); w.y = pk2(v[2], v[3]); w.z = pk2(v[4], v[5]); w.w = pk2(v[6], v[7]);
            ((GAS u32x4*)wcp)[e8] = w; }
    }
    if (part == 1) {
        bf16_t* wsp = (bf16_t*)(a.ws + WS_WS) + (size_t)g * 128 * 1024;
        for (int e8 = t; e8 < 128 * 128; e8 += NWAVES * 64) { const int k0 = (e8 & 127) * 8, q = e8 >> 7, i = k0 >> 4, h0 = k0 & 15, p = q & 63; const bool im = q >= 64;
            const float p1 = Pre[(63 - i) * PST + p], p2 = Pim[(63 - i) * PST + p];
            float v[8];
#pragma unroll
            for (int x = 0; x < 8; ++x) { const float b1 = Bre[p * 16 + h0 + x], b2 = Bim[p * 16 + h0 + x]; v[x] = im ? (p1 * b2 + p2 * b1) : (p1 * b1 - p2 * b2); }
            u32x4 w; w.x = pk2(v[0], v[1]); w.y = pk2(v[2], v[3]); w.z = pk2(v[4], v[5]); w.w = pk2(v[6], v[7]);
            ((GAS u32x4*)wsp)[e8] = w; }
    }
    __syncthreads();
}

typedef const __attribute__((address_space(4))) Args* KArgsT;
__device__ __forceinline__ void p0_prologue(Frame& F) {
    KArgsT ap0 = (KArgsT)__builtin_amdgcn_kernarg_segment_ptr(); asm volatile("" : "+s"(ap0)); Args a;
#pragma unroll
    for (int i = 0; i < N_IN; ++i) a.in[i] = ap0->in[i];
    a.out = ap0->out; a.ws = ap0->ws; a.ph_lo = 0; a.ph_hi = 0; a.li = 0; a.pad = 0;
#ifndef PRO_REP
#define PRO_REP 0
#endif
    for (int rp = 0; rp <= (PRO_REP & 1); ++rp)
    for (int w = F.vcu; w < 2 * SG; w += F.G) s5_tables_group(F, a, w & (SG - 1), w >> 7);
    __syncthreads();
    LAS TDesc* td = (LAS TDesc*)(F.lds + RING_OFF + RING_BYTES - 1024);
    if (F.tid == 0) {
        int first = 0, k = 0;
#define TD(SRC, DST, K_, N_, RS, RO, GAIN) do { td[k].src = (SRC); td[k].dst = (bf16_t*)(DST); td[k].gain = (GAIN); td[k].gain2 = nullptr; td[k].K = (K_); td[k].N = (N_); td[k].ld = (N_); td[k].pad2 = 0; td[k].rs = (RS); td[k].ro = (RO); td[k].first = first; td[k].pad = (k == 12) ? 1 : ((k == 10 || k == 11) ? 2 : ((k == 0 || k == 1) ? 3 : ((k == 2 && F16 && DOWN1_BF16) ? 4 : 0))); first += ((K_) / 128) * ((N_) / 256); ++k; } while (0)
        TD(a.in[I_G1], a.ws + WS_WGU1, D, FF, 256, 0, nullptr);
        TD(a.in[I_U1], a.ws + WS_WGU1, D, FF, 256, 128, nullptr);
        if (WD_TILED) TD(a.in[I_D1], a.ws + WS_WD1, FF, D, 0, D, nullptr); else TD(a.in[I_D1], a.ws + WS_WD1, FF, D, 128, 0, nullptr);
        if (POOL_PREMUL) { TD(a.in[I_WIN] + PW, a.ws + WS_WIN, D, SW, 128, PW, a.in[I_MIXN]); td[k - 1].ld = D; }
        else TD(a.in[I_WIN], a.ws + WS_WIN, D, D, 128, 0, a.in[I_MIXN]);
        TD(a.in[I_WPOOL] + 0 * PGW * PGW, a.ws + WS_WPOOL + 0 * PGW * PGW * 2, PGW, PGW, 128, 0, nullptr);
        TD(a.in[I_WPOOL] + 1 * PGW * PGW, a.ws + WS_WPOOL + 1 * PGW * PGW * 2, PGW, PGW, 128, 0, nullptr);
        TD(a.in[I_WPOOL] + 2 * PGW * PGW, a.ws + WS_WPOOL + 2 * PGW * PGW * 2, PGW, PGW, 128, 0, nullptr);
        TD(a.in[I_WPOOL] + 3 * PGW * PGW, a.ws + WS_WPOOL + 3 * PGW * PGW * 2, PGW, PGW, 128, 0, nullptr);
        TD(a.in[I_WGLU], a.ws + WS_WGLU, SW, SW, 128, 0, nullptr);
        TD(a.in[I_WOUT], a.ws + WS_WOUT, D, D, 128, 0, a.in[I_PON]); td[k - 1].gain2 = a.in[I_SON];
        TD(a.in[I_G2], a.ws + WS_WGU2, D, FF, 256, 0, a.in[I_N2]);
        TD(a.in[I_U2], a.ws + WS_WGU2, D, FF, 256, 128, a.in[I_N2]);
        if (WD_TILED && !FP8_DOWN2) TD(a.in[I_D2], a.ws + WS_WD2, FF, D, 0, D, nullptr); else TD(a.in[I_D2], a.ws + WS_WD2, FF, D, 128, 0, nullptr);
#undef TD
        ((LAS int*)(td + N_TDESC))[0] = first;
    }
    __syncthreads();
    const int nitems = ((LAS int*)(td + N_TDESC))[0];
    LAS unsigned* T = (LAS unsigned*)(F.lds + RING_OFF);
    for (int rp = 0; rp <= ((PRO_REP >> 1) & 1); ++rp) {
    f32x4 vn[16];
    int it = F.vcu;
#define TD_FIND(IT, KK) do { KK = 0; _Pragma("unroll") for (int q_ = 1; q_ < N_TDESC; ++q_) KK += ((IT) >= td[q_].first) ? 1 : 0; } while (0)
    if (it < nitems) { int k; TD_FIND(it, k); p0_item_load(td[k].src, td[k].ld, it - td[k].first, P0_DIM(td[k].K, td[k].N), F.wave, F.lane, vn); }
    for (; it < nitems; it += F.G) {
        f32x4 vc[16];
#pragma unroll
        for (int r = 0; r < 16; ++r) vc[r] = vn[r];
        const int nx = it + F.G;
        if (nx < nitems) { int k; TD_FIND(nx, k); p0_item_load(td[k].src, td[k].ld, nx - td[k].first, P0_DIM(td[k].K, td[k].N), F.wave, F.lane, vn); }
        int k; TD_FIND(it, k);
        if ((INT8_GU2 == 2 && td[k].pad == 2) || (INT8_GU1 && td[k].pad == 3)) p0_item_store_i8(vc, td[k].K, (unsigned char*)td[k].dst, td[k].gain, td[k].rs, td[k].ro, it - td[k].first, P0_DIM(td[k].K, td[k].N), T, F.tid, F.wave, F.lane);
        else if (FP8_DOWN2 && td[k].pad == 1) p0_item_store_fp8(vc, td[k].K, (unsigned char*)td[k].dst, it - td[k].first, P0_DIM(td[k].K, td[k].N), T, F.tid, F.wave, F.lane);
        else { const int itl = it - td[k].first, nblk = P0_DIM(td[k].K, td[k].N); const float* gn = td[k].gain; if (td[k].gain2 && 128 * (P0_KFAST ? itl % nblk : itl / nblk) >= td[k].K / 2) gn = td[k].gain2 - td[k].K / 2;
            p0_item_store(vc, td[k].K, td[k].dst, gn, td[k].rs, td[k].ro, itl, nblk, T, F.tid, F.wave, F.lane, td[k].pad); }
    }
    }
#undef TD_FIND
    for (int rp = 0; rp <= ((PRO_REP >> 2) & 1); ++rp)
    if (POOL_PREMUL) {
        const int gt = F.vcu * (NWAVES * 64) + F.tid, NT = F.G * NWAVES * 64; const float* wi = a.in[I_WIN]; bf16_t* wp = (bf16_t*)(a.ws + WS_WINP);
        for (int e = gt; e < D * (PW / 8); e += NT) { const int k = e >> 8, c8 = e & 255; const f32x4 v0 = __builtin_nontemporal_load((const f32x4*)(wi + (size_t)k * D + c8 * 8)), v1 = __builtin_nontemporal_load((const f32x4*)(wi + (size_t)k * D + c8 * 8 + 4));
            u32x4 w; w.x = cvt_pk_bf16(v0.x, v0.y); w.y = cvt_pk_bf16(v0.z, v0.w); w.z = cvt_pk_bf16(v1.x, v1.y); w.w = cvt_pk_bf16(v1.z, v1.w); *(GAS u32x4*)(wp + (size_t)k * PW + c8 * 8) = w; } }
    if (INT8_GU1) norm_phase_i8(F, a.in[I_X], a.in[I_N1], a.ws + WS_XN); else
    norm_phase_bf16(F, a.in[I_X], a.in[I_N1], (bf16_t*)(a.ws + WS_XN));
}

constexpr int N_PHASES = 14;
__global__ void __launch_bounds__(NWAVES * 64, 2) fwd_kernel(Args args) {
    extern __shared__ __attribute__((aligned(16))) unsigned char lds[];
    Frame F;
    F.lds = (LAS unsigned char*)lds;
    F.MISC = (volatile LAS unsigned*)(F.lds + MISC_OFF);
    F.tid = threadIdx.x; F.lane = F.tid & 63; F.wave = __builtin_amdgcn_readfirstlane(F.tid >> 6);
    F.G = gridDim.x; { const int bx = blockIdx.x; F.vcu = (F.G % 8 == 0) ? (bx % 8) * (F.G / 8) + bx / 8 : bx; }
    typedef const __attribute__((address_space(4))) Args* KArgs;
#define FRESH_ARGS() KArgs ap = (KArgs)__builtin_amdgcn_kernarg_segment_ptr(); asm volatile("" : "+s"(ap)); unsigned char* const ws = ap->ws; (void)ws
    int lo, hi;
    { FRESH_ARGS(); F.ctl = (unsigned*)(ws + WS_CTL); lo = ap->ph_lo; hi = ap->ph_hi; }
    for (int u = F.tid; u < (LDS_BYTES - LDSCTL_OFF) / 4; u += NWAVES * 64) ((LAS unsigned*)(F.lds + LDSCTL_OFF))[u] = 0u;
    __syncthreads();
    XcdBarrier bar; bar.bar = F.ctl + CW_BAR; bar.x = 0; bar.st = nullptr;
    if (MK_N_LAUNCHES == 1) bar = xcd_barrier_post(F.ctl + CW_BAR, F.MISC + 8);
#define GRID_BAR() do { if (MK_N_LAUNCHES == 1) xcd_barrier(bar); } while (0)
#ifndef PH_MASK
#define PH_MASK 0x3fff
#endif
#define IN(k) (((PH_MASK >> (k)) & 1) && lo <= (k) && (k) < hi)
#define BOTH(k) (IN(k) && IN((k) + 1))
#define XN ((bf16_t*)(ws + WS_XN))
#define HB ((bf16_t*)(ws + WS_H))
#define ZPOOL ((bf16_t*)(ws + WS_ZPOOL))
#define AS5 ((bf16_t*)(ws + WS_AS5))
#define DPOOL ((bf16_t*)(ws + WS_DPOOL))
#define YB ((bf16_t*)(ws + WS_Y))
#define YPOOL ((bf16_t*)(ws + WS_YPOOL))
#define YSSM ((bf16_t*)(ws + WS_YSSM))
#define X1 ((bf16_t*)(ws + WS_X1))
#define X2 ((bf16_t*)(ws + WS_X2))
#define PS ((float*)(ws + WS_PS))
    const int bx = (int)blockIdx.x;
#ifndef WGM_DOWN
#define WGM_DOWN 2
#endif
#ifndef WGM_GU
#define WGM_GU 8
#endif
#ifndef REP_MASK
#define REP_MASK 0
#endif
#define PHASE(k) if (IN(k)) for (int rep_ = 0; rep_ <= ((REP_MASK >> (k)) & 1); ++rep_)
#define SEAM(k) if (BOTH(k)) GRID_BAR()
    PHASE(0) { FRESH_ARGS(); p0_prologue(F); } SEAM(0);
    PHASE(1) { FRESH_ARGS(); pg8::PlainGemm P;
        if (INT8_GU1) P.init(XN, ws + WS_WGU1, M, 2 * FF, D / 2, D / 2, D / 2, F.G, bx, WGM_GU); else P.init(XN, ws + WS_WGU1, M, 2 * FF, D, D, D, F.G, bx);
        pg8::EpiSwiGLU<false, false, INT8_GU1 != 0, (F16 && DOWN1_BF16)> E{HB, nullptr, -1, INT8_GU1 ? 1.0f / (AQ1_SCALE * WQ_SCALE) : 1.0f};
        pg8::gemm_phase<pg8::EpiSwiGLU<false, false, INT8_GU1 != 0, (F16 && DOWN1_BF16)>, pg8::PlainGemm, PG8_ALIGN, PG8_SP2, INT8_GU1 ? 2 : 0>(F.lds + RING_OFF, P, E);
        if (POOL_PREMUL) {
            __syncthreads();
            const int half = F.G / 2; const bool tailidle = (F.G == 256);
            pg8::CombGemm C; C.init(ws + WS_WPOOL, ws + WS_WINP, tailidle ? half : F.G, tailidle ? (bx >= half ? bx - half : -1) : bx); pg8::EpiComb EC{(bf16_t*)(ws + WS_WIN), ap->in[I_MIXN]};
            pg8::gemm_phase<pg8::EpiComb, pg8::CombGemm, PG8_ALIGN, PG8_SP2>(F.lds + RING_OFF, C, EC); } } SEAM(1);
    PHASE(2) { FRESH_ARGS(); pg8::PlainGemm P; if (H_TILED && WD_TILED) P.init_tiledAB(HB, ws + WS_WD1, M, D, FF, F.G, bx, WGM_DOWN); else if (H_TILED) P.init_tiledA(HB, ws + WS_WD1, M, D, FF, FF, F.G, bx, WGM_DOWN); else P.init(HB, ws + WS_WD1, M, D, FF, FF, FF, F.G, bx, WGM_DOWN); if (DOWN_REVK) P.reverse_k(); pg8::EpiResNorm<true> E{ap->in[I_X], 0.5f, X1, PS, nullptr};
        pg8::gemm_phase<pg8::EpiResNorm<true>, pg8::PlainGemm, PG8_ALIGN, PG8_SP2, (F16 && DOWN1_BF16) ? 3 : 0>(F.lds + RING_OFF, P, E); } SEAM(2);
    PHASE(4) { FRESH_ARGS(); pg8::PlainGemm P; P.init(X1, ws + WS_WIN, M, D, D, D, D, F.G, bx); pg8::Unit u0; const int pm0 = P.next(0, u0) ? u0.pm : -1; pg8::rstd_table(PS, pm0, F.lds, F.tid); pg8::EpiZ E{ZPOOL, AS5, PS, pm0};
        pg8::gemm_phase<pg8::EpiZ, pg8::PlainGemm, PG8_ALIGN, PG8_SP2>(F.lds + RING_OFF, P, E); } SEAM(4);
    PHASE(5) { FRESH_ARGS();
        const bool split = (F.G == 2 * SG);
        if (POOL_PREMUL) { if (split) pool_out_phase(F, ZPOOL, XN, ap->in[I_PSCALE], (float*)(ws + WS_PS2), SG, F.G - SG); else pool_out_phase(F, ZPOOL, XN, ap->in[I_PSCALE], (float*)(ws + WS_PS2), 0, F.G); }
        else if (split) pool_diff_phase(F, ZPOOL, DPOOL, SG, F.G - SG); else pool_diff_phase(F, ZPOOL, DPOOL, 0, F.G);
        VM_WAIT(); __syncthreads();
        pg8::S5CarryGemm P; P.init(AS5, ws + WS_WS, split ? SG : F.G, split ? (F.vcu < SG ? F.vcu : SG) : bx); pg8::EpiCarry E{AS5, (const float*)(ws + WS_LP)};
        pg8::gemm_phase<pg8::EpiCarry, pg8::S5CarryGemm, false, PG8_SP2>(F.lds + RING_OFF, P, E); __syncthreads(); } SEAM(5);
    PHASE(6) { FRESH_ARGS(); if (!POOL_PREMUL) { pg8::PoolGemm P; P.init(DPOOL, ws + WS_WPOOL, F.G, bx); pg8::EpiPool E{XN, ap->in[I_PSCALE], (float*)(ws + WS_PS2)};
          pg8::gemm_phase<pg8::EpiPool, pg8::PoolGemm, PG8_ALIGN, PG8_SP2>(F.lds + RING_OFF, P, E); }
        { pg8::S5OutGemm P; P.init(AS5, ws + WS_KL, ws + WS_WC, F.G, bx); pg8::EpiS5Y E{YB};
          pg8::gemm_phase<pg8::EpiS5Y, pg8::S5OutGemm, PG8_ALIGN, PG8_SP2>(F.lds + RING_OFF, P, E); } } SEAM(6);
    PHASE(7) { FRESH_ARGS(); pg8::PlainGemm P; P.init(YB, ws + WS_WGLU, M, SW, SW, SW, SW, F.G, bx); pg8::EpiGLU E{YB, XN, ap->in[I_BGLU], (float*)(ws + WS_PS2)};
        pg8::gemm_phase<pg8::EpiGLU, pg8::PlainGemm, PG8_ALIGN, PG8_SP2>(F.lds + RING_OFF, P, E); } SEAM(7);
    PHASE(9) { FRESH_ARGS(); pg8::PlainGemm P; P.init(XN, ws + WS_WOUT, M, D, D, D, D, F.G, bx); P.tmid = PW / pg8::BK;
        pg8::Unit u0; const int pm0 = P.next(0, u0) ? u0.pm : -1; pg8::rstd2_table((const float*)(ws + WS_PS2), pm0, F.lds, F.tid);
        pg8::EpiResNorm<false, INT8_GU2, true> E{X1, 1.0f, X2, PS, ws + WS_X2Q};
        pg8::gemm_phase<pg8::EpiResNorm<false, INT8_GU2, true>, pg8::PlainGemm, PG8_ALIGN, PG8_SP2>(F.lds + RING_OFF, P, E); } SEAM(9);
    PHASE(11) { FRESH_ARGS(); pg8::PlainGemm P;
        if (INT8_GU2 == 2) P.init(ws + WS_X2Q, ws + WS_WGU2, M, 2 * FF, D / 2, D / 2, D / 2, F.G, bx, WGM_GU);
        else P.init(INT8_GU2 == 1 ? (bf16_t*)(ws + WS_X2Q) : X2, ws + WS_WGU2, M, 2 * FF, D, D, D, F.G, bx);
        pg8::Unit u0; const int pm0 = P.next(0, u0) ? u0.pm : -1; pg8::rstd_table(PS, pm0, F.lds, F.tid);
        pg8::EpiSwiGLU<true, FP8_DOWN2 != 0, INT8_GU2 == 2> E{HB, PS, pm0, INT8_GU2 ? 1.0f / (AQ_SCALE * WQ_SCALE) : 1.0f};
        pg8::gemm_phase<pg8::EpiSwiGLU<true, FP8_DOWN2 != 0, INT8_GU2 == 2>, pg8::PlainGemm, PG8_ALIGN, PG8_SP2, INT8_GU2 == 2 ? 2 : 0>(F.lds + RING_OFF, P, E); } SEAM(11);
#if FP8_DOWN2
    PHASE(12) { FRESH_ARGS(); pg8::PlainGemm P; P.init_tiledA(HB, ws + WS_WD2, M, D, FF / 2, FF / 2, F.G, bx, WGM_DOWN); pg8::EpiResNorm<false> E{X2, 0.5f / (H8_SCALE * W8_SCALE), X1, PS, nullptr};
        pg8::gemm_phase<pg8::EpiResNorm<false>, pg8::PlainGemm, PG8_ALIGN, PG8_SP2, 1>(F.lds + RING_OFF, P, E); } SEAM(12);
#else
    PHASE(12) { FRESH_ARGS(); pg8::PlainGemm P; if (H_TILED && WD_TILED) P.init_tiledAB(HB, ws + WS_WD2, M, D, FF, F.G, bx, WGM_DOWN); else if (H_TILED) P.init_tiledA(HB, ws + WS_WD2, M, D, FF, FF, F.G, bx, WGM_DOWN); else P.init(HB, ws + WS_WD2, M, D, FF, FF, FF, F.G, bx, WGM_DOWN); if (DOWN_REVK) P.reverse_k(); pg8::EpiResNorm<false> E{X2, 0.5f, X1, PS, nullptr};
        pg8::gemm_phase<pg8::EpiResNorm<false>, pg8::PlainGemm, PG8_ALIGN, PG8_SP2>(F.lds + RING_OFF, P, E); } SEAM(12);
#endif
    PHASE(13) { FRESH_ARGS(); norm_phase_final(F, X1, PS, ap->in[I_FN], ap->out); }
#undef PHASE
#undef SEAM
#undef IN
#undef BOTH
#undef FRESH_ARGS
#undef GRID_BAR
}

extern "C" void kernel_launch(void* const* d_in, const int* in_sizes, int n_in, void* d_out, int out_size, void* d_ws, size_t ws_size, hipStream_t stream) {
    static int grid = 0;
    if (grid == 0) {
        if (n_in != N_IN || in_sizes[0] != M * D || out_size != M * D || ws_size < WS_END) { fprintf(stderr, "kernel_launch: unexpected shapes (n_in %d, in0 %d, out %d, ws %zu)\n", n_in, n_in > 0 ? in_sizes[0] : -1, out_size, ws_size); grid = -1; return; }
        int dev = 0, cus = 0, per_cu = 0;
        if (hipGetDevice(&dev) != hipSuccess || hipDeviceGetAttribute(&cus, hipDeviceAttributeMultiprocessorCount, dev) != hipSuccess) { grid = -1; return; }
        if (hipFuncSetAttribute((const void*)fwd_kernel, hipFuncAttributeMaxDynamicSharedMemorySize, LDS_BYTES) != hipSuccess) { fprintf(stderr, "kernel_launch: hipFuncSetAttribute failed\n"); grid = -1; return; }
        if (hipOccupancyMaxActiveBlocksPerMultiprocessor(&per_cu, (const void*)fwd_kernel, NWAVES * 64, LDS_BYTES) != hipSuccess || per_cu < 1) fprintf(stderr, "kernel_launch: occupancy query says %d\n", per_cu);
        (void)hipGetLastError();
        grid = cus;
    }
    if (grid < 0) return;
    if (hipMemsetAsync((char*)d_ws + WS_CTL, 0, CTL_ZERO_BYTES, stream) != hipSuccess) return;
    Args a{};
    for (int i = 0; i < N_IN; ++i) a.in[i] = (const float*)d_in[i];
    a.out = (float*)d_out; a.ws = (unsigned char*)d_ws; a.pad = 0;
    if (MK_N_LAUNCHES == 1) { a.ph_lo = 0; a.ph_hi = N_PHASES; a.li = 0; hipLaunchKernelGGL(fwd_kernel, dim3(grid), dim3(NWAVES * 64), LDS_BYTES, stream, a); }
    else for (int p = 0; p < N_PHASES; ++p) { a.ph_lo = p; a.ph_hi = p + 1; a.li = p; hipLaunchKernelGGL(fwd_kernel, dim3(grid), dim3(NWAVES * 64), LDS_BYTES, stream, a); }
}
```

Measured before the change: 5.812 ms.

## Switch mixer-path GEMMs to bf16 and restructure pre-MMA wait and priority

Adds a MIX_BF16 path: the w_in and w_out weights are packed as bf16, and the activations feeding those GEMMs (X1, pool/S5 outputs) are stored as true bf16 instead of fp16. Phases 4 and 9 now run bf16 MFMA (mode 3). Separately, a FAST_ENTRY option replaces the per-stage vmcnt/lgkmcnt waits before each MMA block with a single combined s_waitcnt followed by raising wave priority before the barrier. Priority is now reset only after the second MMA of each pair. The precision change mainly targets fp16 range and overflow concerns in the mixer path and is roughly speed-neutral, while the wait and priority change targets scheduling overhead at the barriers.

```diff
diff --git a/kernel.hip b/kernel.hip
--- a/kernel.hip
+++ b/kernel.hip
@@ -28,6 +28,9 @@
 #endif
 #ifndef PG8_SPLIT
 #define PG8_SPLIT 0
+#endif
+#ifndef FAST_ENTRY
+#define FAST_ENTRY 1
 #endif
 #ifndef FP8_SCALE_ARG
 #define FP8_SCALE_ARG 0
@@ -88,6 +91,9 @@
 typedef _Float16 f16x2 __attribute__((ext_vector_type(2)));
 typedef _Float16 f16x8 __attribute__((ext_vector_type(8)));
 __device__ __forceinline__ unsigned cvt_pk_truebf16(float lo, float hi) { unsigned r; asm volatile("v_cvt_pk_bf16_f32 %0, %1, %2" : "=v"(r) : "v"(lo), "v"(hi)); return r; }
+#ifndef MIX_BF16
+#define MIX_BF16 1
+#endif
 #ifndef DOWN1_BF16
 #define DOWN1_BF16 1
 #endif
@@ -95,12 +101,14 @@
 __device__ __forceinline__ unsigned cvt_pk_bf16(float lo, float hi) { return __builtin_bit_cast(unsigned, __builtin_convertvector((f32x2){lo, hi}, f16x2)); }
 __device__ __forceinline__ unsigned f2bf(float f) { return (unsigned)__builtin_bit_cast(unsigned short, (_Float16)f); }
 __device__ __forceinline__ unsigned pk2(float lo, float hi) { return cvt_pk_bf16(lo, hi); }
+__device__ __forceinline__ unsigned pk16m(float lo, float hi) { return MIX_BF16 ? cvt_pk_truebf16(lo, hi) : cvt_pk_bf16(lo, hi); }
 __device__ __forceinline__ float bf_lo(unsigned w) { return (float)__builtin_bit_cast(f16x2, w).x; }
 __device__ __forceinline__ float bf_hi(unsigned w) { return (float)__builtin_bit_cast(f16x2, w).y; }
 #else
 __device__ __forceinline__ unsigned cvt_pk_bf16(float lo, float hi) { unsigned r; asm volatile("v_cvt_pk_bf16_f32 %0, %1, %2" : "=v"(r) : "v"(lo), "v"(hi)); return r; }
 __device__ __forceinline__ unsigned f2bf(float f) { unsigned u = __builtin_bit_cast(unsigned, f); return (u + 0x7fffu + ((u >> 16) & 1u)) >> 16; }
 __device__ __forceinline__ unsigned pk2(float lo, float hi) { return f2bf(lo) | (f2bf(hi) << 16); }
+__device__ __forceinline__ unsigned pk16m(float lo, float hi) { return cvt_pk_bf16(lo, hi); }
 __device__ __forceinline__ float bf_lo(unsigned w) { return __builtin_bit_cast(float, w << 16); }
 __device__ __forceinline__ float bf_hi(unsigned w) { return __builtin_bit_cast(float, w & 0xffff0000u); }
 #endif
@@ -354,7 +362,7 @@
 #pragma unroll
     for (int i = 0; i < 8; ++i) { float t = (p[i].x + p[i].y) + (p[i].z + p[i].w); t += __shfl_xor(t, 16); t += __shfl_xor(t, 32); rs[i] = 1.0f / sqrtf(t * (1.f / D) + NORM_EPS); }
 }
-template <bool BASE_F32, int QOUT = 0, bool ROWSC = false> struct EpiResNorm {
+template <bool BASE_F32, int QOUT = 0, bool ROWSC = false, bool OUT_MIX = false, bool BASE_MIX = false> struct EpiResNorm {
     static constexpr bool PERM = true, AFTER_DRAIN = false, IDEMPOTENT = false;
     const void* base; float alpha; bf16_t* xb; float* ps; void* xq;
     __device__ __forceinline__ void operator()(const Acc& acc, const Unit& u, int wr, int wc, int fr, int fq, LAS unsigned char* lds, int tid) const {
@@ -378,7 +386,9 @@
                     for (int bj = 0; bj < 2; ++bj) {
                         if constexpr (BASE_F32) { if (XP_EPI) { bv[mm][bj][0] = __builtin_bit_cast(f32x4, xp_to_frag(xslot, fr, fq, lane, __builtin_bit_cast(u32x4, bv[mm][bj][0]))); bv[mm][bj][1] = __builtin_bit_cast(f32x4, xp_to_frag(xslot, fr, fq, lane, __builtin_bit_cast(u32x4, bv[mm][bj][1]))); } }
                         else { const u32x4 q = XP_EPI ? xp_to_frag(xslot, fr, fq, lane, bq[mm][bj]) : bq[mm][bj];
-                            bv[mm][bj][0] = (f32x4){bf_lo(q.x), bf_hi(q.x), bf_lo(q.y), bf_hi(q.y)}; bv[mm][bj][1] = (f32x4){bf_lo(q.z), bf_hi(q.z), bf_lo(q.w), bf_hi(q.w)}; } } }
+                            if constexpr (BASE_MIX && F16 && MIX_BF16) { bv[mm][bj][0] = (f32x4){__builtin_bit_cast(float, q.x << 16), __builtin_bit_cast(float, q.x & 0xffff0000u), __builtin_bit_cast(float, q.y << 16), __builtin_bit_cast(float, q.y & 0xffff0000u)};
+                                bv[mm][bj][1] = (f32x4){__builtin_bit_cast(float, q.z << 16), __builtin_bit_cast(float, q.z & 0xffff0000u), __builtin_bit_cast(float, q.w << 16), __builtin_bit_cast(float, q.w & 0xffff0000u)}; }
+                            else { bv[mm][bj][0] = (f32x4){bf_lo(q.x), bf_hi(q.x), bf_lo(q.y), bf_hi(q.y)}; bv[mm][bj][1] = (f32x4){bf_lo(q.z), bf_hi(q.z), bf_lo(q.w), bf_hi(q.w)}; } } } }
 #pragma unroll
                 for (int mm = 0; mm < 2; ++mm) { const int m = 2 * mp + mm; const size_t off = (size_t)(row0 + ai * HALF + m * 16) * D + col0, offT = (size_t)(rowT + ai * HALF + m * 16) * D + colT; float ss = 0.f;
 #pragma unroll
@@ -386,7 +396,7 @@
                         float al = alpha; if constexpr (ROWSC) al *= ((const LAS float*)(lds + EPI_LDS_OFF + 4096))[ai * HALF + wr * 64 + m * 16 + fr];
                         const f32x4 h0 = bv[mm][bj][0] + acc[ai][bj][m][0] * al, h1 = bv[mm][bj][1] + acc[ai][bj][m][1] * al;
                         ss += (h0[0] * h0[0] + h0[1] * h0[1]) + (h0[2] * h0[2] + h0[3] * h0[3]) + (h1[0] * h1[0] + h1[1] * h1[1]) + (h1[2] * h1[2] + h1[3] * h1[3]);
-                        u32x4 w; w.x = cvt_pk_bf16(h0[0], h0[1]); w.y = cvt_pk_bf16(h0[2], h0[3]); w.z = cvt_pk_bf16(h1[0], h1[1]); w.w = cvt_pk_bf16(h1[2], h1[3]);
+                        u32x4 w; if constexpr (OUT_MIX) { w.x = pk16m(h0[0], h0[1]); w.y = pk16m(h0[2], h0[3]); w.z = pk16m(h1[0], h1[1]); w.w = pk16m(h1[2], h1[3]); } else { w.x = cvt_pk_bf16(h0[0], h0[1]); w.y = cvt_pk_bf16(h0[2], h0[3]); w.z = cvt_pk_bf16(h1[0], h1[1]); w.w = cvt_pk_bf16(h1[2], h1[3]); }
                         ST16(xb, (unsigned)(offT + bj * HALF) * 2u, XP_EPI ? xp_to_rows(xslot, fr, fq, lane, w) : w);
                         if constexpr (QOUT == 1) { u32x4 q; q.x = cvt_pk_bf16(qint8(h0[0] * AQ_SCALE), qint8(h0[1] * AQ_SCALE)); q.y = cvt_pk_bf16(qint8(h0[2] * AQ_SCALE), qint8(h0[3] * AQ_SCALE));
                             q.z = cvt_pk_bf16(qint8(h1[0] * AQ_SCALE), qint8(h1[1] * AQ_SCALE)); q.w = cvt_pk_bf16(qint8(h1[2] * AQ_SCALE), qint8(h1[3] * AQ_SCALE));
@@ -484,7 +494,7 @@
             for (int m = 0; m < 4; ++m) { bf16_t* rowp = O + (size_t)(row0 + ai * HALF + m * 16) * D + col0;
 #pragma unroll
                 for (int bj = 0; bj < 2; ++bj) { const f32x4 v0 = acc[ai][bj][m][0] * gv[bj][0], v1 = acc[ai][bj][m][1] * gv[bj][1];
-                    u32x4 w; w.x = cvt_pk_bf16(v0[0], v0[1]); w.y = cvt_pk_bf16(v0[2], v0[3]); w.z = cvt_pk_bf16(v1[0], v1[1]); w.w = cvt_pk_bf16(v1[2], v1[3]);
+                    u32x4 w; w.x = pk16m(v0[0], v0[1]); w.y = pk16m(v0[2], v0[3]); w.z = pk16m(v1[0], v1[1]); w.w = pk16m(v1[2], v1[3]);
                     *(u32x4*)(rowp + bj * HALF) = w; } }
     }
 };
@@ -526,7 +536,7 @@
                     float o[8]; o[0] = bf_lo(yv.x) * fast_sigmoid(v0[0]); o[1] = bf_hi(yv.x) * fast_sigmoid(v0[1]); o[2] = bf_lo(yv.y) * fast_sigmoid(v0[2]); o[3] = bf_hi(yv.y) * fast_sigmoid(v0[3]);
                     o[4] = bf_lo(yv.z) * fast_sigmoid(v1[0]); o[5] = bf_hi(yv.z) * fast_sigmoid(v1[1]); o[6] = bf_lo(yv.w) * fast_sigmoid(v1[2]); o[7] = bf_hi(yv.w) * fast_sigmoid(v1[3]);
                     ss += (o[0] * o[0] + o[1] * o[1]) + (o[2] * o[2] + o[3] * o[3]) + (o[4] * o[4] + o[5] * o[5]) + (o[6] * o[6] + o[7] * o[7]);
-                    u32x4 w; w.x = cvt_pk_bf16(o[0], o[1]); w.y = cvt_pk_bf16(o[2], o[3]); w.z = cvt_pk_bf16(o[4], o[5]); w.w = cvt_pk_bf16(o[6], o[7]);
+                    u32x4 w; w.x = pk16m(o[0], o[1]); w.y = pk16m(o[2], o[3]); w.z = pk16m(o[4], o[5]); w.w = pk16m(o[6], o[7]);
                     ST16(O, ((unsigned)row * D + SW + col0 + bj * HALF) * 2u, w); }
                 ss8[ai * 4 + m] = ss; }
         tile_row_ss(ss8, ps2, u.pm, 8 + u.pn, wr, wc, fr, fq, lds, tid);
@@ -580,7 +590,7 @@
         else { _Pragma("unroll") for (int k = 0; k < 2; ++k) dst[m][k] = *(const LAS bf16x8*)(lds + PG8_SA(b, h) + aoff + m * 2048 + k * 1024); } } } while (0)
 #define PG8_LDB(dst, b, h) do { _Pragma("unroll") for (int n = 0; n < 2; ++n) { if constexpr (FP8) { dst##8[n].lo = *(const LAS i32x4*)(lds + PG8_SB(b, h) + boff + n * 2048); dst##8[n].hi = *(const LAS i32x4*)(lds + PG8_SB(b, h) + boff + n * 2048 + 1024); } \
         else { _Pragma("unroll") for (int k = 0; k < 2; ++k) dst[n][k] = *(const LAS bf16x8*)(lds + PG8_SB(b, h) + boff + n * 2048 + k * 1024); } } } while (0)
-#define PG8_MMA(ai, bj, At, Bt) do { __builtin_amdgcn_s_setprio(1); \
+#define PG8_MMA(ai, bj, At, Bt) do { if (!FAST_ENTRY) __builtin_amdgcn_s_setprio(1); \
         if constexpr (FP8) { _Pragma("unroll") for (int m = 0; m < 4; ++m) _Pragma("unroll") for (int n = 0; n < 2; ++n) \
             acc[ai][bj][m][n] = __builtin_amdgcn_mfma_scale_f32_16x16x128_f8f6f4(Bt##8[n], At##8[m], acc[ai][bj][m][n], 0, 0, 0, FP8_SCALE_ARG, 0, FP8_SCALE_ARG); } \
         else if constexpr (MODE == 2) { _Pragma("unroll") for (int o_ = 0; o_ < 8; ++o_) _Pragma("unroll") for (int k = 0; k < 2; ++k) { const int m = MMA_NM ? (o_ & 3) : (o_ >> 1), n = MMA_NM ? (o_ >> 2) : (o_ & 1); \
@@ -589,9 +599,10 @@
             acc[ai][bj][m][n] = (F16 && MODE != 3) ? __builtin_amdgcn_mfma_f32_16x16x32_f16(__builtin_bit_cast(f16x8, Bt[n][k]), __builtin_bit_cast(f16x8, At[m][k]), acc[ai][bj][m][n], 0, 0, 0) \
                                     : __builtin_amdgcn_mfma_f32_16x16x32_bf16(Bt[n][k], At[m][k], acc[ai][bj][m][n], 0, 0, 0); if (MMA_PIN) __builtin_amdgcn_sched_barrier(0); \
             if (DUP_MFMA) dummy[(m * 2 + n) & 3] = __builtin_amdgcn_mfma_f32_16x16x32_bf16(Bt[n][k], At[m][k], dummy[(m * 2 + n) & 3], 0, 0, 0); } } \
-        __builtin_amdgcn_s_setprio(0); } while (0)
+        if (!FAST_ENTRY || (bj) == 1) __builtin_amdgcn_s_setprio(0); } while (0)
 #define PG8_WAIT_V(n) asm volatile("s_waitcnt vmcnt(" #n ")" ::: "memory")
 #define PG8_WAIT_L(n) asm volatile("s_waitcnt lgkmcnt(" #n ")" ::: "memory")
+#define PG8_PRE_MMA() do { if (FAST_ENTRY) { asm volatile("" ::: "memory"); __builtin_amdgcn_s_waitcnt(0x0078); asm volatile("" ::: "memory"); __builtin_amdgcn_s_setprio(1); PG8_BAR; __builtin_amdgcn_sched_barrier(0); } else { PG8_WAIT_V(8); PG8_WAIT_L(0); PG8_BAR; } } while (0)
 #define PG8_BAR __builtin_amdgcn_s_barrier()
 #define PG8_SCHED __builtin_amdgcn_sched_barrier(0)
     Unit cur, nxt; int ui = 0;
@@ -647,22 +658,22 @@
             const char* a3 = a2 + kstepA; const char* b3 = b2 + kb;
             if constexpr (SP2) {
             PG8_LDB(B0, 0, 0); PG8_LDB(B1, 0, 1); PG8_SCHED; PG8_LDA(At, 0, 0); PG8_STA(PG8_SA(1, 1), a1 + hstepA);
-            PG8_WAIT_V(8); PG8_WAIT_L(0); PG8_BAR; PG8_MMA(0, 0, At, B0); PG8_MMA(0, 1, At, B1); PG8_BAR; PG8_SCHED;
+            PG8_PRE_MMA(); PG8_MMA(0, 0, At, B0); PG8_MMA(0, 1, At, B1); PG8_BAR; PG8_SCHED;
 #if PG8_SPLIT
             PG8_LDA(At, 0, 1); PG8_STAGE(PG8_SB(0, 0), b2, vb0, db);
             PG8_WAIT_V(4); PG8_WAIT_L(0); PG8_BAR; PG8_MMA(1, 0, At, B0); PG8_SCHED; PG8_STAGE(PG8_SB(0, 1), b2 + hb, vb0, db); PG8_SCHED; PG8_MMA(1, 1, At, B1); PG8_SCHED; PG8_STA(PG8_SA(0, 0), a2); PG8_BAR; PG8_SCHED;
 #else
             PG8_LDA(At, 0, 1); PG8_STAGE(PG8_SB(0, 0), b2, vb0, db); PG8_STAGE(PG8_SB(0, 1), b2 + hb, vb0, db); PG8_STA(PG8_SA(0, 0), a2);
-            PG8_WAIT_V(8); PG8_WAIT_L(0); PG8_BAR; PG8_MMA(1, 0, At, B0); PG8_MMA(1, 1, At, B1); PG8_BAR; PG8_SCHED;
+            PG8_PRE_MMA(); PG8_MMA(1, 0, At, B0); PG8_MMA(1, 1, At, B1); PG8_BAR; PG8_SCHED;
 #endif
             PG8_LDB(B0, 1, 0); PG8_LDB(B1, 1, 1); PG8_SCHED; PG8_LDA(At, 1, 0); PG8_STA(PG8_SA(0, 1), a2 + hstepA);
-            PG8_WAIT_V(8); PG8_WAIT_L(0); PG8_BAR; PG8_MMA(0, 0, At, B0); PG8_MMA(0, 1, At, B1); PG8_BAR; PG8_SCHED;
+            PG8_PRE_MMA(); PG8_MMA(0, 0, At, B0); PG8_MMA(0, 1, At, B1); PG8_BAR; PG8_SCHED;
 #if PG8_SPLIT
             PG8_LDA(At, 1, 1); PG8_STAGE(PG8_SB(1, 0), b3, vb0, db);
             PG8_WAIT_V(4); PG8_WAIT_L(0); PG8_BAR; PG8_MMA(1, 0, At, B0); PG8_SCHED; PG8_STAGE(PG8_SB(1, 1), b3 + hb, vb0, db); PG8_SCHED; PG8_MMA(1, 1, At, B1); PG8_SCHED; PG8_STA(PG8_SA(1, 0), a3); PG8_BAR; PG8_SCHED;
 #else
             PG8_LDA(At, 1, 1); PG8_STAGE(PG8_SB(1, 0), b3, vb0, db); PG8_STAGE(PG8_SB(1, 1), b3 + hb, vb0, db); PG8_STA(PG8_SA(1, 0), a3);
-            PG8_WAIT_V(8); PG8_WAIT_L(0); PG8_BAR; PG8_MMA(1, 0, At, B0); PG8_MMA(1, 1, At, B1); PG8_BAR; PG8_SCHED;
+            PG8_PRE_MMA(); PG8_MMA(1, 0, At, B0); PG8_MMA(1, 1, At, B1); PG8_BAR; PG8_SCHED;
 #endif
             } else {
             PG8_LDB(B0, 0, 0); PG8_SCHED; PG8_LDA(At, 0, 0); PG8_STA(PG8_SA(1, 1), a1 + hstepA);
@@ -715,6 +726,7 @@
 #undef PG8_MMA
 #undef PG8_WAIT_V
 #undef PG8_WAIT_L
+#undef PG8_PRE_MMA
 #undef PG8_BAR
 #undef PG8_SCHED
 }
@@ -1024,7 +1036,7 @@
             float o[8]; float ss = 0.f;
 #pragma unroll
             for (int e = 0; e < 8; ++e) { o[e] = (sum[e] * inv - f[e]) * sc[e]; ss += o[e] * o[e]; }
-            u32x4 ov; ov.x = cvt_pk_bf16(o[0], o[1]); ov.y = cvt_pk_bf16(o[2], o[3]); ov.z = cvt_pk_bf16(o[4], o[5]); ov.w = cvt_pk_bf16(o[6], o[7]);
+            u32x4 ov; ov.x = pk16m(o[0], o[1]); ov.y = pk16m(o[2], o[3]); ov.z = pk16m(o[4], o[5]); ov.w = pk16m(o[6], o[7]);
             yp[(long)r * (D / 8)] = ov;
             ss = wave_sum(ss);
             if (F.lane == 0) { ps2[(size_t)(tok0 + r) * 16 + g] = ss; ps2[(size_t)(tok0 + r) * 16 + 4 + g] = 0.f; }
@@ -1124,7 +1136,7 @@
     LAS TDesc* td = (LAS TDesc*)(F.lds + RING_OFF + RING_BYTES - 1024);
     if (F.tid == 0) {
         int first = 0, k = 0;
-#define TD(SRC, DST, K_, N_, RS, RO, GAIN) do { td[k].src = (SRC); td[k].dst = (bf16_t*)(DST); td[k].gain = (GAIN); td[k].gain2 = nullptr; td[k].K = (K_); td[k].N = (N_); td[k].ld = (N_); td[k].pad2 = 0; td[k].rs = (RS); td[k].ro = (RO); td[k].first = first; td[k].pad = (k == 12) ? 1 : ((k == 10 || k == 11) ? 2 : ((k == 0 || k == 1) ? 3 : ((k == 2 && F16 && DOWN1_BF16) ? 4 : 0))); first += ((K_) / 128) * ((N_) / 256); ++k; } while (0)
+#define TD(SRC, DST, K_, N_, RS, RO, GAIN) do { td[k].src = (SRC); td[k].dst = (bf16_t*)(DST); td[k].gain = (GAIN); td[k].gain2 = nullptr; td[k].K = (K_); td[k].N = (N_); td[k].ld = (N_); td[k].pad2 = 0; td[k].rs = (RS); td[k].ro = (RO); td[k].first = first; td[k].pad = (k == 12) ? 1 : ((k == 10 || k == 11) ? 2 : ((k == 0 || k == 1) ? 3 : (((k == 2 && F16 && DOWN1_BF16) || ((k == 3 || k == 9) && F16 && MIX_BF16)) ? 4 : 0))); first += ((K_) / 128) * ((N_) / 256); ++k; } while (0)
         TD(a.in[I_G1], a.ws + WS_WGU1, D, FF, 256, 0, nullptr);
         TD(a.in[I_U1], a.ws + WS_WGU1, D, FF, 256, 128, nullptr);
         if (WD_TILED) TD(a.in[I_D1], a.ws + WS_WD1, FF, D, 0, D, nullptr); else TD(a.in[I_D1], a.ws + WS_WD1, FF, D, 128, 0, nullptr);
@@ -1228,10 +1240,10 @@
             const int half = F.G / 2; const bool tailidle = (F.G == 256);
             pg8::CombGemm C; C.init(ws + WS_WPOOL, ws + WS_WINP, tailidle ? half : F.G, tailidle ? (bx >= half ? bx - half : -1) : bx); pg8::EpiComb EC{(bf16_t*)(ws + WS_WIN), ap->in[I_MIXN]};
             pg8::gemm_phase<pg8::EpiComb, pg8::CombGemm, PG8_ALIGN, PG8_SP2>(F.lds + RING_OFF, C, EC); } } SEAM(1);
-    PHASE(2) { FRESH_ARGS(); pg8::PlainGemm P; if (H_TILED && WD_TILED) P.init_tiledAB(HB, ws + WS_WD1, M, D, FF, F.G, bx, WGM_DOWN); else if (H_TILED) P.init_tiledA(HB, ws + WS_WD1, M, D, FF, FF, F.G, bx, WGM_DOWN); else P.init(HB, ws + WS_WD1, M, D, FF, FF, FF, F.G, bx, WGM_DOWN); if (DOWN_REVK) P.reverse_k(); pg8::EpiResNorm<true> E{ap->in[I_X], 0.5f, X1, PS, nullptr};
-        pg8::gemm_phase<pg8::EpiResNorm<true>, pg8::PlainGemm, PG8_ALIGN, PG8_SP2, (F16 && DOWN1_BF16) ? 3 : 0>(F.lds + RING_OFF, P, E); } SEAM(2);
+    PHASE(2) { FRESH_ARGS(); pg8::PlainGemm P; if (H_TILED && WD_TILED) P.init_tiledAB(HB, ws + WS_WD1, M, D, FF, F.G, bx, WGM_DOWN); else if (H_TILED) P.init_tiledA(HB, ws + WS_WD1, M, D, FF, FF, F.G, bx, WGM_DOWN); else P.init(HB, ws + WS_WD1, M, D, FF, FF, FF, F.G, bx, WGM_DOWN); if (DOWN_REVK) P.reverse_k(); pg8::EpiResNorm<true, 0, false, true> E{ap->in[I_X], 0.5f, X1, PS, nullptr};
+        pg8::gemm_phase<pg8::EpiResNorm<true, 0, false, true>, pg8::PlainGemm, PG8_ALIGN, PG8_SP2, (F16 && DOWN1_BF16) ? 3 : 0>(F.lds + RING_OFF, P, E); } SEAM(2);
     PHASE(4) { FRESH_ARGS(); pg8::PlainGemm P; P.init(X1, ws + WS_WIN, M, D, D, D, D, F.G, bx); pg8::Unit u0; const int pm0 = P.next(0, u0) ? u0.pm : -1; pg8::rstd_table(PS, pm0, F.lds, F.tid); pg8::EpiZ E{ZPOOL, AS5, PS, pm0};
-        pg8::gemm_phase<pg8::EpiZ, pg8::PlainGemm, PG8_ALIGN, PG8_SP2>(F.lds + RING_OFF, P, E); } SEAM(4);
+        pg8::gemm_phase<pg8::EpiZ, pg8::PlainGemm, PG8_ALIGN, PG8_SP2, (F16 && MIX_BF16) ? 3 : 0>(F.lds + RING_OFF, P, E); } SEAM(4);
     PHASE(5) { FRESH_ARGS();
         const bool split = (F.G == 2 * SG);
         if (POOL_PREMUL) { if (split) pool_out_phase(F, ZPOOL, XN, ap->in[I_PSCALE], (float*)(ws + WS_PS2), SG, F.G - SG); else pool_out_phase(F, ZPOOL, XN, ap->in[I_PSCALE], (float*)(ws + WS_PS2), 0, F.G); }
@@ -1247,8 +1259,8 @@
         pg8::gemm_phase<pg8::EpiGLU, pg8::PlainGemm, PG8_ALIGN, PG8_SP2>(F.lds + RING_OFF, P, E); } SEAM(7);
     PHASE(9) { FRESH_ARGS(); pg8::PlainGemm P; P.init(XN, ws + WS_WOUT, M, D, D, D, D, F.G, bx); P.tmid = PW / pg8::BK;
         pg8::Unit u0; const int pm0 = P.next(0, u0) ? u0.pm : -1; pg8::rstd2_table((const float*)(ws + WS_PS2), pm0, F.lds, F.tid);
-        pg8::EpiResNorm<false, INT8_GU2, true> E{X1, 1.0f, X2, PS, ws + WS_X2Q};
-        pg8::gemm_phase<pg8::EpiResNorm<false, INT8_GU2, true>, pg8::PlainGemm, PG8_ALIGN, PG8_SP2>(F.lds + RING_OFF, P, E); } SEAM(9);
+        pg8::EpiResNorm<false, INT8_GU2, true, false, true> E{X1, 1.0f, X2, PS, ws + WS_X2Q};
+        pg8::gemm_phase<pg8::EpiResNorm<false, INT8_GU2, true, false, true>, pg8::PlainGemm, PG8_ALIGN, PG8_SP2, (F16 && MIX_BF16) ? 3 : 0>(F.lds + RING_OFF, P, E); } SEAM(9);
     PHASE(11) { FRESH_ARGS(); pg8::PlainGemm P;
         if (INT8_GU2 == 2) P.init(ws + WS_X2Q, ws + WS_WGU2, M, 2 * FF, D / 2, D / 2, D / 2, F.G, bx, WGM_GU);
         else P.init(INT8_GU2 == 1 ? (bf16_t*)(ws + WS_X2Q) : X2, ws + WS_WGU2, M, 2 * FF, D, D, D, F.G, bx);
```

Measured after the change: 5.745 ms (median of 2 runs). Within noise of the previous version (-1.1%).
